# Optimization experiments

Hardware: AMD Instinct MI355X
Metric: run time of the kernel (lower is better)

The kernel has to match this reference:

```python
"""One post-norm (DeepNorm) hybrid encoder layer with parallel head groups.

Inputs:
  x         (BATCH, SEQ, D_MODEL) float32  token states
  mem       (BATCH, N_MEM, D_MODEL) float32  fixed memory tokens
  positions (BATCH, SEQ) int32  absolute token positions (rotary)
  + per-layer parameters stacked on a leading DEPTH axis.
Output: (BATCH, SEQ, D_MODEL).

Layer: h <- LayerNorm(alpha*h + W_out concat_g[ RMSNorm_g(mixer_g) * SiLU(gate_g) ])
with head groups: A = bidirectional dilated sliding-window attention (3 dilation
patterns merged by softmax denominators, partial rotary), B = multi-head latent
attention (low-rank q / kv, decoupled rotary key), M = cross-attention into mem.
"""
import jax, jax.numpy as jnp
from jax import lax
import numpy as np

D_MODEL = 1024
BATCH = 16
SEQ = 2048
DEPTH = 1

D_MIX = 2 * D_MODEL
A_HEADS = 16
A_HEAD_DIM = 64
A_WIDTH = A_HEADS * A_HEAD_DIM
A_ROT_DIM = A_HEAD_DIM // 4
DILATED_PATTERNS = ((128, 1), (512, 4), (2048, 16))
MLA_HEADS = 8
MLA_Q_RANK = 256
MLA_KV_RANK = 128
MLA_NOPE_DIM = 64
MLA_ROPE_DIM = 32
MLA_V_DIM = 64
MLA_WIDTH = MLA_HEADS * MLA_V_DIM
N_MEM = 256
MEM_HEADS = 4
MEM_HEAD_DIM = 128
MEM_WIDTH = MEM_HEADS * MEM_HEAD_DIM

ROPE_THETA = 500000.0
Q_BLOCK = 128
NORM_EPS = 1e-5
NEG_INF = -1e30
DEEPNORM_ALPHA = (2 * DEPTH) ** 0.25
DEEPNORM_BETA = (8 * DEPTH) ** -0.25

IN_SPLITS = (A_WIDTH, A_WIDTH, A_WIDTH, A_WIDTH,
             MLA_Q_RANK, MLA_KV_RANK, MLA_ROPE_DIM, MLA_WIDTH,
             MEM_WIDTH, MEM_WIDTH)
D_IN = sum(IN_SPLITS)


def _layer_norm(x, g, b):
    xf = x.astype(jnp.float32)
    mu = jnp.mean(xf, axis=-1, keepdims=True)
    var = jnp.mean(jnp.square(xf - mu), axis=-1, keepdims=True)
    return ((xf - mu) * lax.rsqrt(var + NORM_EPS) * g.astype(jnp.float32) + b.astype(jnp.float32)).astype(x.dtype)


def _rms_norm(x, g, out_dtype):
    xf = x.astype(jnp.float32)
    ms = jnp.mean(jnp.square(xf), axis=-1, keepdims=True)
    return (xf * lax.rsqrt(ms + NORM_EPS) * g.astype(jnp.float32)).astype(out_dtype)


def _rope(x, pos):
    """Rotate-half rotary on all of x's last dim. x: (B,S,H,R), pos: (B,S)."""
    r = x.shape[-1]
    inv_freq = ROPE_THETA ** (-(jnp.arange(0, r, 2, dtype=jnp.float32) / r))
    ang = pos.astype(jnp.float32)[..., None] * inv_freq
    cos, sin = jnp.cos(ang)[:, :, None, :], jnp.sin(ang)[:, :, None, :]
    xf = x.astype(jnp.float32)
    x1, x2 = xf[..., : r // 2], xf[..., r // 2:]
    return jnp.concatenate([x1 * cos - x2 * sin, x2 * cos + x1 * sin], axis=-1).astype(x.dtype)


def _partial_rope(x, pos):
    return jnp.concatenate([_rope(x[..., :A_ROT_DIM], pos), x[..., A_ROT_DIM:]], axis=-1)


def _window_attn(q, k, v, n_side):
    """Centred sliding window (|offset| <= n_side) via banded blocks of n_side queries.
    q,k: (N,L,H,E), v: (N,L,H,Ev). Returns normalised output (N,L,H,Ev) and lse (N,L,H)."""
    n, length, h, e = q.shape
    blk = n_side
    nb = -(-length // blk)
    pad = nb * blk - length
    qb = jnp.pad(q, ((0, 0), (0, pad), (0, 0), (0, 0))).reshape(n, nb, blk, h, e).astype(jnp.float32)

    def bands(t):
        tb = jnp.pad(t, ((0, 0), (blk, pad + blk), (0, 0), (0, 0))).reshape(n, nb + 2, blk, h, t.shape[-1])
        return jnp.concatenate([tb[:, :-2], tb[:, 1:-1], tb[:, 2:]], axis=2).astype(jnp.float32)

    kb, vb = bands(k), bands(v)
    qpos = jnp.arange(nb)[:, None] * blk + jnp.arange(blk)[None, :]
    kpos = (jnp.arange(nb)[:, None] - 1) * blk + jnp.arange(3 * blk)[None, :]
    off = kpos[:, None, :] - qpos[:, :, None]
    valid = (jnp.abs(off) <= n_side) & (kpos[:, None, :] >= 0) & (kpos[:, None, :] < length)
    s = jnp.einsum('nbqhe,nbkhe->nbhqk', qb, kb) * (e ** -0.5)
    s = jnp.where(valid[None, :, None], s, NEG_INF)
    m = jnp.max(s, axis=-1, keepdims=True)
    p = jnp.exp(s - m)
    den = jnp.sum(p, axis=-1, keepdims=True)
    o = jnp.einsum('nbhqk,nbkhe->nbqhe', p / den, vb).reshape(n, nb * blk, h, vb.shape[-1])[:, :length]
    lse = (m + jnp.log(den))[..., 0]
    lse = lse.transpose(0, 1, 3, 2).reshape(n, nb * blk, h)[:, :length]
    return o, lse


def _dilated_attention(q, k, v):
    """LongNet-style mixture of dilations, bidirectional. q,k,v: (B,S,H,E)."""
    b, s, h, e = q.shape
    outs, lses = [], []
    for window, dil in DILATED_PATTERNS:
        n_side = window // (2 * dil)
        length = s // dil

        def to_sub(t):
            return t.reshape(b, length, dil, h, t.shape[-1]).transpose(0, 2, 1, 3, 4).reshape(b * dil, length, h, t.shape[-1])

        o, lse = _window_attn(to_sub(q), to_sub(k), to_sub(v), n_side)
        outs.append(o.reshape(b, dil, length, h, e).transpose(0, 2, 1, 3, 4).reshape(b, s, h, e))
        lses.append(lse.reshape(b, dil, length, h).transpose(0, 2, 1, 3).reshape(b, s, h))
    w = jax.nn.softmax(jnp.stack(lses, axis=0), axis=0)
    return jnp.einsum('gbsh,gbshe->bshe', w, jnp.stack(outs, axis=0))


def _mla_attention(q_nope, q_rope, k_nope, k_rope, v):
    """Dense bidirectional MLA, swept over query blocks.
    q_nope,k_nope: (B,S,H,Dn); q_rope: (B,S,H,Dr); k_rope: (B,S,Dr) shared; v: (B,S,H,Dv)."""
    b, s, h, _ = q_nope.shape
    scale = (MLA_NOPE_DIM + MLA_ROPE_DIM) ** -0.5
    nq = s // Q_BLOCK
    kn, kr, vf = k_nope.astype(jnp.float32), k_rope.astype(jnp.float32), v.astype(jnp.float32)

    def blocks(t):
        return t.reshape((b, nq, Q_BLOCK) + t.shape[2:]).swapaxes(0, 1)

    def one_block(args):
        qn, qr = args
        sc = (jnp.einsum('bqhe,bkhe->bhqk', qn.astype(jnp.float32), kn)
              + jnp.einsum('bqhr,bkr->bhqk', qr.astype(jnp.float32), kr)) * scale
        p = jax.nn.softmax(sc, axis=-1)
        return jnp.einsum('bhqk,bkhe->bqhe', p, vf)

    o = lax.map(one_block, (blocks(q_nope), blocks(q_rope)))
    return o.swapaxes(0, 1).reshape(b, s, h, v.shape[-1])


def _memory_attention(q, k, v):
    """q: (B,S,H,E); k,v: (B,M,H,E); no positions on memory."""
    sc = jnp.einsum('bshe,bmhe->bhsm', q.astype(jnp.float32), k.astype(jnp.float32)) * (q.shape[-1] ** -0.5)
    p = jax.nn.softmax(sc, axis=-1)
    return jnp.einsum('bhsm,bmhe->bshe', p, v.astype(jnp.float32))


def _hybrid_layer(h, pos, mem, w_in, g_cq, g_ckv, w_uq, w_ukv, w_mem_kv,
                  g_out_a, g_out_b, g_out_m, w_out, g_post, b_post):
    b, s, _ = h.shape
    dt = h.dtype
    idx = [int(i) for i in np.cumsum(IN_SPLITS)[:-1]]
    proj = h @ w_in
    a_q, a_k, a_v, a_g, c_q, c_kv, b_kr, b_g, m_q, m_g = jnp.split(proj, idx, axis=-1)

    hd = (b, s, A_HEADS, A_HEAD_DIM)
    y_a = _dilated_attention(_partial_rope(a_q.reshape(hd), pos),
                             _partial_rope(a_k.reshape(hd), pos),
                             a_v.reshape(hd)).reshape(b, s, A_WIDTH)

    q = (_rms_norm(c_q, g_cq, dt) @ w_uq).reshape(b, s, MLA_HEADS, MLA_NOPE_DIM + MLA_ROPE_DIM)
    q_nope, q_rope = q[..., :MLA_NOPE_DIM], _rope(q[..., MLA_NOPE_DIM:], pos)
    kv = (_rms_norm(c_kv, g_ckv, dt) @ w_ukv).reshape(b, s, MLA_HEADS, MLA_NOPE_DIM + MLA_V_DIM)
    k_nope, v = kv[..., :MLA_NOPE_DIM], kv[..., MLA_NOPE_DIM:]
    k_rope = _rope(b_kr[:, :, None, :], pos)[:, :, 0]
    y_b = _mla_attention(q_nope, q_rope, k_nope, k_rope, v).reshape(b, s, MLA_WIDTH)

    mkv = mem @ w_mem_kv
    mk = mkv[..., :MEM_WIDTH].reshape(b, -1, MEM_HEADS, MEM_HEAD_DIM)
    mv = mkv[..., MEM_WIDTH:].reshape(b, -1, MEM_HEADS, MEM_HEAD_DIM)
    y_m = _memory_attention(m_q.reshape(b, s, MEM_HEADS, MEM_HEAD_DIM), mk, mv).reshape(b, s, MEM_WIDTH)

    y = jnp.concatenate([_rms_norm(y_a, g_out_a, dt) * jax.nn.silu(a_g),
                         _rms_norm(y_b, g_out_b, dt) * jax.nn.silu(b_g),
                         _rms_norm(y_m, g_out_m, dt) * jax.nn.silu(m_g)], axis=-1)
    sub = y @ w_out
    return _layer_norm(DEEPNORM_ALPHA * h + sub, g_post, b_post)


def setup_inputs(seed: int = 0) -> dict:
    key = jax.random.key(seed)
    ks = jax.random.split(key, 20)
    f32 = jnp.float32

    def nrm(k, shape, fan_in, scale=1.0):
        return jax.random.normal(k, shape, f32) * (fan_in ** -0.5) * scale

    def gain(k, shape):
        return 1.0 + 0.02 * jax.random.normal(k, shape, f32)

    x = jax.random.normal(ks[0], (BATCH, SEQ, D_MODEL), f32)
    mem = jax.random.normal(ks[1], (BATCH, N_MEM, D_MODEL), f32)
    offsets = jax.random.randint(ks[2], (BATCH, 1), 0, 4096, dtype=jnp.int32)
    positions = offsets + jnp.arange(SEQ, dtype=jnp.int32)[None, :]
    return {
        "x": x,
        "mem": mem,
        "positions": positions,
        "g_emb": gain(ks[3], (D_MODEL,)),
        "b_emb": 0.02 * jax.random.normal(ks[4], (D_MODEL,), f32),
        "w_in": nrm(ks[5], (DEPTH, D_MODEL, D_IN), D_MODEL),
        "g_cq": gain(ks[6], (DEPTH, MLA_Q_RANK)),
        "g_ckv": gain(ks[7], (DEPTH, MLA_KV_RANK)),
        "w_uq": nrm(ks[8], (DEPTH, MLA_Q_RANK, MLA_HEADS * (MLA_NOPE_DIM + MLA_ROPE_DIM)), MLA_Q_RANK),
        "w_ukv": nrm(ks[9], (DEPTH, MLA_KV_RANK, MLA_HEADS * (MLA_NOPE_DIM + MLA_V_DIM)), MLA_KV_RANK),
        "w_mem_kv": nrm(ks[10], (DEPTH, D_MODEL, 2 * MEM_WIDTH), D_MODEL),
        "g_out_a": gain(ks[11], (DEPTH, A_WIDTH)),
        "g_out_b": gain(ks[12], (DEPTH, MLA_WIDTH)),
        "g_out_m": gain(ks[13], (DEPTH, MEM_WIDTH)),
        "w_out": nrm(ks[14], (DEPTH, D_MIX, D_MODEL), D_MIX, DEEPNORM_BETA),
        "g_post": gain(ks[15], (DEPTH, D_MODEL)),
        "b_post": 0.02 * jax.random.normal(ks[16], (DEPTH, D_MODEL), f32),
    }


def reference(x, mem, positions, g_emb, b_emb, w_in, g_cq, g_ckv, w_uq, w_ukv, w_mem_kv,
              g_out_a, g_out_b, g_out_m, w_out, g_post, b_post):
    h = _layer_norm(x, g_emb, b_emb)
    for l in range(DEPTH):
        h = _hybrid_layer(h, positions, mem, w_in[l], g_cq[l], g_ckv[l], w_uq[l], w_ukv[l], w_mem_kv[l],
                          g_out_a[l], g_out_b[l], g_out_m[l], w_out[l], g_post[l], b_post[l])
    return h
```

## Files before the change

kernel.hip:

```cpp
#include <hip/hip_runtime.h>
#include <hip/hip_cooperative_groups.h>
#include <cstdio>
#include <cstdint>
namespace cg = cooperative_groups;

#define LAS __attribute__((address_space(3)))
#define DI __device__ __forceinline__
typedef unsigned short bf16_t;
typedef short bf16x8 __attribute__((ext_vector_type(8)));
typedef short s16x4 __attribute__((ext_vector_type(4)));
typedef float f32x4 __attribute__((ext_vector_type(4)));
typedef float f32x2 __attribute__((ext_vector_type(2)));
typedef float f32x16 __attribute__((ext_vector_type(16)));
typedef unsigned u32x4 __attribute__((ext_vector_type(4)));
typedef unsigned u32x2 __attribute__((ext_vector_type(2)));
typedef __bf16 bf16x2_t __attribute__((ext_vector_type(2)));

constexpr int BATCH = 16, SEQ = 2048, DM = 1024, T = BATCH * SEQ, NMEM = 256;
constexpr int NP = 6144;
constexpr int C_AQ = 0, C_AK = 1024, C_AV = 2048, C_AG = 3072, C_BG = 4096, C_MG = 4608, C_MQ = 5120, C_CQ = 5632, C_CKV = 5888, C_KR = 6016;
constexpr float EPS = 1e-5f;
constexpr float LOG2E = 1.4426950408889634f;
constexpr float ALPHA = 1.189207115002721f;
constexpr float NEGBIG = -1e30f;

constexpr size_t MiB = 1u << 20;
constexpr size_t WS_PROJ = 0, WS_KVB = 384 * MiB, WS_WIN = 448 * MiB, WS_WOUT = 460 * MiB, WS_WMEM = 464 * MiB, WS_WUQ = 466 * MiB, WS_WUKV = 467 * MiB,
                 WS_MEMB = 468 * MiB, WS_MKV = 476 * MiB, WS_ROPEA = 484 * MiB, WS_ROPEB = 486 * MiB, WS_XSTAT = 490 * MiB, WS_SSQQ = 491 * MiB, WS_SSQKV = 492 * MiB,
                 WS_SSQY = 493 * MiB, WS_PSTAT = 497 * MiB, WS_BAR = 501 * MiB, WS_END = 502 * MiB;
constexpr size_t OUT_H = 0, OUT_QB = 64 * MiB;

constexpr int LDS_BYTES = 155648;
constexpr int NTHREADS = 512;

DI unsigned cvtpk(float lo, float hi) { f32x2 v = {lo, hi}; bf16x2_t b = __builtin_convertvector(v, bf16x2_t); return __builtin_bit_cast(unsigned, b); }
DI float bf2f(unsigned short u) { return __builtin_bit_cast(float, (unsigned)u << 16); }
DI float wave_sum(float v) {
#pragma unroll
    for (int o = 1; o < 64; o <<= 1) v += __shfl_xor(v, o);
    return v;
}
DI float fast_exp2(float x) { return __builtin_amdgcn_exp2f(x); }
DI float silu(float g) { return g * __builtin_amdgcn_rcpf(1.0f + fast_exp2(-g * LOG2E)); }

namespace pg8 {
constexpr int BM = 256, BK = 64, HALF = 128, HTB = HALF * BK * 2, STAGE_BYTES = 8 * HTB, NXCD = 8, WGM = 8;
__host__ __device__ __forceinline__ int lds_byte(int r, int c) { const int st = (r >> 4) * 2 + (c >> 5), rr = r & 15, cc = c & 31, ob = rr * 64 + cc * 2; return st * 1024 + (ob ^ (((ob >> 9) & 1) << 5)); }
__host__ __device__ __forceinline__ void stage_rc(int b, int& R, int& C) { const int st = b / 1024, sb = b % 1024, swz = sb ^ (((sb >> 9) & 1) << 5); R = (st >> 1) * 16 + swz / 64; C = (st & 1) * 32 + (swz % 64) / 2; }
__host__ __device__ __forceinline__ int perm32(int rho) { const int n = rho >> 4, i = rho & 15; return 8 * (i >> 2) + 4 * n + (i & 3); }

struct Unit { int pm, pn; };
struct Gemm { const bf16_t* A; const bf16_t* Bt; int lda, ldb, K; };

struct StaticOrder {
    int nM, nN, nwg, G, c;
    __device__ void init(int M, int N, int G_, int c_) { nM = M / BM; nN = N / BM; nwg = nM * nN; G = G_; c = c_; }
    __device__ bool next(int i, Unit& u) const {
        const long L = (long)i * G + c; if (L >= nwg) return false;
        int wgid = (int)L; { const int q = nwg / NXCD, r = nwg % NXCD, xcd = wgid % NXCD, off = wgid / NXCD; wgid = (xcd < r ? xcd * (q + 1) : r * (q + 1) + (xcd - r) * q) + off; }
        const int nig = WGM * nN, gid = wgid / nig, fm = gid * WGM, gsz = (nM - fm) < WGM ? (nM - fm) : WGM;
        u.pm = fm + ((wgid % nig) % gsz); u.pn = (wgid % nig) / gsz; return true;
    }
};

template <class Epi, bool HOOK>
DI void gemm_phase(LAS unsigned char* lds, const Gemm g, const StaticOrder& S, const Epi& E) {
    int tid_ = threadIdx.x; asm volatile("" : "+v"(tid_));
    const int tid = tid_, wid = __builtin_amdgcn_readfirstlane(tid >> 6), lane = tid & 63, wr = wid >> 2, wc = wid & 3, fr = lane & 15, fq = lane >> 4;
    const int K = g.K, nt = K / BK;
    unsigned voffA[2], voffB[2];
#pragma unroll
    for (int i = 0; i < 2; ++i) { int R, C; stage_rc(tid * 16 + i * 8192, R, C); const int Rb = (R & ~31) + perm32(R & 31);
        voffA[i] = (unsigned)(R * g.lda + C) * 2u; voffB[i] = (unsigned)(Rb * g.ldb + C) * 2u; }
    const size_t kstep = (size_t)(BK * 2);
    const size_t hstepA = (size_t)HALF * g.lda * 2, hstepB = (size_t)HALF * g.ldb * 2;
    const size_t tstepA = 2 * hstepA, tstepB = 2 * hstepB;
    const unsigned ldsw = (unsigned)wid * 1024u;
    const int aoff = lds_byte(wr * 64 + fr, fq * 8), boff = lds_byte(wc * 32 + fr, fq * 8);
#define PG8_SA(b, h) (((b) * 2 + (h)) * HTB)
#define PG8_SB(b, h) ((4 + (b) * 2 + (h)) * HTB)
#define PG8_STAGE(bufoff, gbase, voff) do { _Pragma("unroll") for (int _i = 0; _i < 2; ++_i) \
        __builtin_amdgcn_global_load_lds((const unsigned*)((const char*)(gbase) + (voff)[_i]), (LAS unsigned*)(lds + (bufoff) + ldsw + _i * 8192), 16, 0, 0); } while (0)
#define PG8_LDA(dst, b, h) do { _Pragma("unroll") for (int m = 0; m < 4; ++m) _Pragma("unroll") for (int k = 0; k < 2; ++k) dst[m][k] = *(const LAS bf16x8*)(lds + PG8_SA(b, h) + aoff + m * 2048 + k * 1024); } while (0)
#define PG8_LDB(dst, b, h) do { _Pragma("unroll") for (int n = 0; n < 2; ++n) _Pragma("unroll") for (int k = 0; k < 2; ++k) dst[n][k] = *(const LAS bf16x8*)(lds + PG8_SB(b, h) + boff + n * 2048 + k * 1024); } while (0)
#define PG8_MMA(ai, bj, At, Bt) do { __builtin_amdgcn_s_setprio(1); _Pragma("unroll") for (int m = 0; m < 4; ++m) _Pragma("unroll") for (int n = 0; n < 2; ++n) _Pragma("unroll") for (int k = 0; k < 2; ++k) \
        acc[ai][bj][m][n] = __builtin_amdgcn_mfma_f32_16x16x32_bf16(Bt[n][k], At[m][k], acc[ai][bj][m][n], 0, 0, 0); __builtin_amdgcn_s_setprio(0); } while (0)
#define PG8_WAIT_V(n) asm volatile("s_waitcnt vmcnt(" #n ")" ::: "memory")
#define PG8_WAIT_L(n) asm volatile("s_waitcnt lgkmcnt(" #n ")" ::: "memory")
#define PG8_BAR __builtin_amdgcn_s_barrier()
#define PG8_SCHED __builtin_amdgcn_sched_barrier(0)
    Unit cur, nxt; int ui = 0;
    if (!S.next(0, cur)) return;
    f32x4 acc[2][2][4][2];
#pragma unroll
    for (int a = 0; a < 2; ++a)
#pragma unroll
        for (int b = 0; b < 2; ++b)
#pragma unroll
            for (int m = 0; m < 4; ++m)
#pragma unroll
                for (int n = 0; n < 2; ++n) acc[a][b][m][n] = (f32x4){0.f, 0.f, 0.f, 0.f};
    bf16x8 At[4][2], B0[2][2], B1[2][2];
    const char* cA = (const char*)g.A + (size_t)cur.pm * tstepA; const char* cB = (const char*)g.Bt + (size_t)cur.pn * tstepB;
    PG8_STAGE(PG8_SB(0, 0), cB, voffB); PG8_STAGE(PG8_SB(0, 1), cB + hstepB, voffB); PG8_STAGE(PG8_SA(0, 0), cA, voffA); PG8_STAGE(PG8_SA(0, 1), cA + hstepA, voffA);
    if (wr == 1) PG8_BAR;
    PG8_WAIT_V(2); PG8_BAR;
    PG8_STAGE(PG8_SB(1, 0), cB + kstep, voffB); PG8_STAGE(PG8_SA(1, 0), cA + kstep, voffA); PG8_STAGE(PG8_SB(1, 1), cB + hstepB + kstep, voffB);
    PG8_WAIT_V(6); PG8_BAR;
    for (;;) {
        const bool has_next = S.next(ui + 1, nxt);
        const char* nA = has_next ? (const char*)g.A + (size_t)nxt.pm * tstepA : cA; const char* nB = has_next ? (const char*)g.Bt + (size_t)nxt.pn * tstepB : cB;
#pragma unroll 1
        for (int t = 0; t < nt; t += 2) {
            const bool last = (t == nt - 2);
            const char* a1 = cA + (size_t)(t + 1) * kstep;
            const char* a2 = last ? nA : cA + (size_t)(t + 2) * kstep; const char* b2 = last ? nB : cB + (size_t)(t + 2) * kstep;
            const char* a3 = a2 + kstep; const char* b3 = b2 + kstep;
            if constexpr (HOOK) { if (t == 16 || t == 24) E.hook(acc, ui, t, wr, fr); }
            PG8_LDB(B0, 0, 0); PG8_LDB(B1, 0, 1); PG8_SCHED; PG8_LDA(At, 0, 0); PG8_STAGE(PG8_SA(1, 1), a1 + hstepA, voffA);
            PG8_WAIT_V(8); PG8_WAIT_L(0); PG8_BAR; PG8_MMA(0, 0, At, B0); PG8_MMA(0, 1, At, B1); PG8_BAR; PG8_SCHED;
            PG8_LDA(At, 0, 1); PG8_STAGE(PG8_SB(0, 0), b2, voffB); PG8_STAGE(PG8_SB(0, 1), b2 + hstepB, voffB); PG8_STAGE(PG8_SA(0, 0), a2, voffA);
            PG8_WAIT_V(8); PG8_WAIT_L(0); PG8_BAR; PG8_MMA(1, 0, At, B0); PG8_MMA(1, 1, At, B1); PG8_BAR; PG8_SCHED;
            PG8_LDB(B0, 1, 0); PG8_LDB(B1, 1, 1); PG8_SCHED; PG8_LDA(At, 1, 0); PG8_STAGE(PG8_SA(0, 1), a2 + hstepA, voffA);
            PG8_WAIT_V(8); PG8_WAIT_L(0); PG8_BAR; PG8_MMA(0, 0, At, B0); PG8_MMA(0, 1, At, B1); PG8_BAR; PG8_SCHED;
            PG8_LDA(At, 1, 1); PG8_STAGE(PG8_SB(1, 0), b3, voffB); PG8_STAGE(PG8_SB(1, 1), b3 + hstepB, voffB); PG8_STAGE(PG8_SA(1, 0), a3, voffA);
            PG8_WAIT_V(8); PG8_WAIT_L(0); PG8_BAR; PG8_MMA(1, 0, At, B0); PG8_MMA(1, 1, At, B1); PG8_BAR; PG8_SCHED;
        }
        if (wr == 0) PG8_BAR;
        E(acc, cur, ui, wr, wc, fr, fq);
        if (!has_next) break;
#pragma unroll
        for (int a = 0; a < 2; ++a)
#pragma unroll
            for (int b = 0; b < 2; ++b)
#pragma unroll
                for (int m = 0; m < 4; ++m)
#pragma unroll
                    for (int n = 0; n < 2; ++n) acc[a][b][m][n] = (f32x4){0.f, 0.f, 0.f, 0.f};
        cur = nxt; cA = nA; cB = nB; ++ui;
        if (wr == 1) PG8_BAR;
    }
    PG8_WAIT_V(0);
    PG8_BAR;
#undef PG8_SA
#undef PG8_SB
#undef PG8_STAGE
#undef PG8_LDA
#undef PG8_LDB
#undef PG8_MMA
#undef PG8_WAIT_V
#undef PG8_WAIT_L
#undef PG8_BAR
#undef PG8_SCHED
}
}
using pg8::Unit;

DI void rope4(f32x4& v0, f32x4& v1, const f32x4 cs0, const f32x4 cs1) {
    f32x4 a = v0, b = v1;
    v0[0] = a[0] * cs0[0] - a[1] * cs0[1]; v0[1] = a[1] * cs0[0] + a[0] * cs0[1];
    v0[2] = a[2] * cs0[2] - a[3] * cs0[3]; v0[3] = a[3] * cs0[2] + a[2] * cs0[3];
    v1[0] = b[0] * cs1[0] - b[1] * cs1[1]; v1[1] = b[1] * cs1[0] + b[0] * cs1[1];
    v1[2] = b[2] * cs1[2] - b[3] * cs1[3]; v1[3] = b[3] * cs1[2] + b[2] * cs1[3];
}
DI void store8(bf16_t* p, const f32x4 v0, const f32x4 v1) {
    u32x4 w; w.x = cvtpk(v0[0], v0[1]); w.y = cvtpk(v0[2], v0[3]); w.z = cvtpk(v1[0], v1[1]); w.w = cvtpk(v1[2], v1[3]);
    *(u32x4*)p = w;
}

struct EpiProj {
    bf16_t* O; const float* ropeA; const float* ropeB; float* ssqq; float* ssqkv;
    DI void hook(f32x4 (&)[2][2][4][2], int, int, int, int) const {}
    DI void operator()(const f32x4 (&acc)[2][2][4][2], const Unit& u, int ui, int wr, int wc, int fr, int fq) const {
        const int row0 = u.pm * 256 + wr * 64 + fr, col0 = u.pn * 256 + wc * 32 + 8 * fq;
        const bool rA = (u.pn < 8) && ((wc & 1) == 0) && (fq < 2);
        const bool rB = (u.pn == 23) && (wc == 0);
        const bool sq = (u.pn >= 22);
#pragma unroll
        for (int ai = 0; ai < 2; ++ai)
#pragma unroll
            for (int m = 0; m < 4; ++m) {
                const int row = row0 + ai * 128 + m * 16;
                f32x4 ca0, ca1, cb0, cb1;
                if (rA) { ca0 = *(const f32x4*)(ropeA + (size_t)row * 16 + 8 * fq); ca1 = *(const f32x4*)(ropeA + (size_t)row * 16 + 8 * fq + 4); }
                if (rB) { cb0 = *(const f32x4*)(ropeB + (size_t)row * 32 + 8 * fq); cb1 = *(const f32x4*)(ropeB + (size_t)row * 32 + 8 * fq + 4); }
                float s0 = 0.f, s1 = 0.f;
#pragma unroll
                for (int bj = 0; bj < 2; ++bj) {
                    f32x4 v0 = acc[ai][bj][m][0], v1 = acc[ai][bj][m][1];
                    const float q = (v0[0] * v0[0] + v0[1] * v0[1]) + (v0[2] * v0[2] + v0[3] * v0[3]) + (v1[0] * v1[0] + v1[1] * v1[1]) + (v1[2] * v1[2] + v1[3] * v1[3]);
                    if (bj == 0) s0 = q; else s1 = q;
                    if (rA) rope4(v0, v1, ca0, ca1);
                    if (rB && bj == 1) rope4(v0, v1, cb0, cb1);
                    store8(O + (size_t)row * NP + col0 + bj * 128, v0, v1);
                }
                if (sq) {
                    float s = (u.pn == 22) ? (s0 + s1) : s0;
                    s += __shfl_xor(s, 16); s += __shfl_xor(s, 32);
                    if (fq == 0) { float* d = (u.pn == 22) ? ssqq : ssqkv; d[(size_t)row * 4 + wc] = s; }
                }
            }
    }
};
struct EpiQ {
    bf16_t* O; const float* ropeB; const float* ssqq;
    DI void hook(f32x4 (&)[2][2][4][2], int, int, int, int) const {}
    DI void operator()(const f32x4 (&acc)[2][2][4][2], const Unit& u, int ui, int wr, int wc, int fr, int fq) const {
        const int row0 = u.pm * 256 + wr * 64 + fr, col0 = u.pn * 256 + wc * 32 + 8 * fq;
#pragma unroll
        for (int ai = 0; ai < 2; ++ai)
#pragma unroll
            for (int m = 0; m < 4; ++m) {
                const int row = row0 + ai * 128 + m * 16;
                const f32x4 sq = *(const f32x4*)(ssqq + (size_t)row * 4);
                const float rs = __builtin_amdgcn_rsqf(((sq[0] + sq[1]) + (sq[2] + sq[3])) * (1.0f / 256.0f) + EPS);
#pragma unroll
                for (int bj = 0; bj < 2; ++bj) {
                    f32x4 v0 = acc[ai][bj][m][0] * rs, v1 = acc[ai][bj][m][1] * rs;
                    const int cg0 = u.pn * 256 + bj * 128 + wc * 32;
                    if ((cg0 % 96) == 64) { const f32x4 cb0 = *(const f32x4*)(ropeB + (size_t)row * 32 + 8 * fq), cb1 = *(const f32x4*)(ropeB + (size_t)row * 32 + 8 * fq + 4); rope4(v0, v1, cb0, cb1); }
                    store8(O + (size_t)row * 768 + col0 + bj * 128, v0, v1);
                }
                asm volatile("" ::: "memory");
            }
    }
};
struct EpiKV {
    bf16_t* O; const float* ssqkv;
    DI void hook(f32x4 (&)[2][2][4][2], int, int, int, int) const {}
    DI void operator()(const f32x4 (&acc)[2][2][4][2], const Unit& u, int ui, int wr, int wc, int fr, int fq) const {
        const int row0 = u.pm * 256 + wr * 64 + fr, col0 = u.pn * 256 + wc * 32 + 8 * fq;
#pragma unroll
        for (int ai = 0; ai < 2; ++ai)
#pragma unroll
            for (int m = 0; m < 4; ++m) {
                const int row = row0 + ai * 128 + m * 16;
                const f32x4 sq = *(const f32x4*)(ssqkv + (size_t)row * 4);
                const float rs = __builtin_amdgcn_rsqf(((sq[0] + sq[1]) + (sq[2] + sq[3])) * (1.0f / 128.0f) + EPS);
#pragma unroll
                for (int bj = 0; bj < 2; ++bj) store8(O + (size_t)row * 1024 + col0 + bj * 128, acc[ai][bj][m][0] * rs, acc[ai][bj][m][1] * rs);
                asm volatile("" ::: "memory");
            }
    }
};
struct EpiPlain {
    bf16_t* O; int ldc;
    DI void hook(f32x4 (&)[2][2][4][2], int, int, int, int) const {}
    DI void operator()(const f32x4 (&acc)[2][2][4][2], const Unit& u, int ui, int wr, int wc, int fr, int fq) const {
        const int row0 = u.pm * 256 + wr * 64 + fr, col0 = u.pn * 256 + wc * 32 + 8 * fq;
#pragma unroll
        for (int ai = 0; ai < 2; ++ai)
#pragma unroll
            for (int m = 0; m < 4; ++m) {
                const int row = row0 + ai * 128 + m * 16;
#pragma unroll
                for (int bj = 0; bj < 2; ++bj) store8(O + (size_t)row * ldc + col0 + bj * 128, acc[ai][bj][m][0], acc[ai][bj][m][1]);
            }
    }
};
struct EpiOut {
    bf16_t* stage; const bf16_t* hb; float* pstat;
    const LAS f32x4* rtab;
    DI void hook(f32x4 (&acc)[2][2][4][2], int ui, int t, int wr, int fr) const {
#pragma unroll
        for (int ai = 0; ai < 2; ++ai)
#pragma unroll
            for (int m = 0; m < 4; ++m) {
                const f32x4 r = rtab[ui * 256 + ai * 128 + wr * 64 + m * 16 + fr];
                const float f = (t == 16) ? r[0] : r[1];
#pragma unroll
                for (int bj = 0; bj < 2; ++bj) { acc[ai][bj][m][0] = acc[ai][bj][m][0] * f; acc[ai][bj][m][1] = acc[ai][bj][m][1] * f; }
            }
    }
    DI void operator()(const f32x4 (&acc)[2][2][4][2], const Unit& u, int ui, int wr, int wc, int fr, int fq) const {
        const int col0 = u.pn * 256 + wc * 32 + 8 * fq;
#pragma unroll
        for (int ai = 0; ai < 2; ++ai)
#pragma unroll
            for (int m = 0; m < 4; ++m) {
                const int rl = ai * 128 + wr * 64 + m * 16 + fr, row = u.pm * 256 + rl;
                const float rsm = rtab[ui * 256 + rl][2];
                float s = 0.f, q = 0.f;
#pragma unroll
                for (int bj = 0; bj < 2; ++bj) {
                    const u32x4 hw = *(const u32x4*)(hb + (size_t)row * DM + col0 + bj * 128);
                    const f32x4 h0 = {__builtin_bit_cast(float, hw.x << 16), __builtin_bit_cast(float, hw.x & 0xffff0000u), __builtin_bit_cast(float, hw.y << 16), __builtin_bit_cast(float, hw.y & 0xffff0000u)};
                    const f32x4 h1 = {__builtin_bit_cast(float, hw.z << 16), __builtin_bit_cast(float, hw.z & 0xffff0000u), __builtin_bit_cast(float, hw.w << 16), __builtin_bit_cast(float, hw.w & 0xffff0000u)};
                    const f32x4 v0 = acc[ai][bj][m][0] * rsm + h0 * ALPHA, v1 = acc[ai][bj][m][1] * rsm + h1 * ALPHA;
                    store8(stage + (size_t)row * NP + col0 + bj * 128, v0, v1);
                    s += ((v0[0] + v0[1]) + (v0[2] + v0[3])) + ((v1[0] + v1[1]) + (v1[2] + v1[3]));
                    q += ((v0[0] * v0[0] + v0[1] * v0[1]) + (v0[2] * v0[2] + v0[3] * v0[3])) + ((v1[0] * v1[0] + v1[1] * v1[1]) + (v1[2] * v1[2] + v1[3] * v1[3]));
                }
                s += __shfl_xor(s, 16); s += __shfl_xor(s, 32); q += __shfl_xor(q, 16); q += __shfl_xor(q, 32);
                if (fq == 0) *(f32x2*)(pstat + ((size_t)row * 16 + u.pn * 4 + wc) * 2) = (f32x2){s, q};
            }
    }
};

DI float xhalf_max(float x) { float a = x, b = x; asm volatile("s_nop 1\n\tv_permlane32_swap_b32 %0, %1" : "+v"(a), "+v"(b)); return fmaxf(a, b); }
#define MFMA32(a, b, c) __builtin_amdgcn_mfma_f32_32x32x16_bf16((a), (b), (c), 0, 0, 0)
DI int crow(int reg, int h) { return (reg & 3) + 8 * (reg >> 2) + 4 * h; }
DI s16x4 vtr(const LAS char* p) { return __builtin_bit_cast(s16x4, __builtin_amdgcn_ds_read_tr16_b64_v4i16((LAS s16x4*)p)); }
DI bf16x8 pack8(const f32x16& x, int s) {
    u32x4 p; p.x = cvtpk(x[8 * s], x[8 * s + 1]); p.y = cvtpk(x[8 * s + 2], x[8 * s + 3]); p.z = cvtpk(x[8 * s + 4], x[8 * s + 5]); p.w = cvtpk(x[8 * s + 6], x[8 * s + 7]);
    return __builtin_bit_cast(bf16x8, p);
}
DI float max16(const f32x16& s) {
    float a = fmaxf(fmaxf(s[0], s[1]), fmaxf(s[2], s[3])), b = fmaxf(fmaxf(s[4], s[5]), fmaxf(s[6], s[7]));
    float c = fmaxf(fmaxf(s[8], s[9]), fmaxf(s[10], s[11])), d = fmaxf(fmaxf(s[12], s[13]), fmaxf(s[14], s[15]));
    return fmaxf(fmaxf(a, b), fmaxf(c, d));
}


template <int DV>
DI void epi_rows(LAS float* buf, const f32x16* o, float inv, bf16_t* gy0  , int gp, float* ssq0, int lane) {
    constexpr int P = DV + 4, CH = DV / 8, RPI = 64 / CH, NIT = 32 / RPI;
    const int r32 = lane & 31, h = lane >> 5;
#pragma unroll
    for (int d = 0; d < DV / 32; ++d)
#pragma unroll
        for (int g = 0; g < 4; ++g) *(LAS f32x4*)(buf + r32 * P + 32 * d + 8 * g + 4 * h) = (f32x4){o[d][4 * g] * inv, o[d][4 * g + 1] * inv, o[d][4 * g + 2] * inv, o[d][4 * g + 3] * inv};
    asm volatile("" ::: "memory");
    const int c = lane % CH, q0 = lane / CH;
#pragma unroll
    for (int i = 0; i < NIT; ++i) {
        const int q = q0 + RPI * i;
        const f32x4 a0 = *(const LAS f32x4*)(buf + q * P + 8 * c), a1 = *(const LAS f32x4*)(buf + q * P + 8 * c + 4);
        bf16_t* gy = gy0 + (size_t)q * gp + 8 * c;
        const u32x4 gw = *(const u32x4*)gy;
        float sq = (a0[0] * a0[0] + a0[1] * a0[1]) + (a0[2] * a0[2] + a0[3] * a0[3]) + (a1[0] * a1[0] + a1[1] * a1[1]) + (a1[2] * a1[2] + a1[3] * a1[3]);
#pragma unroll
        for (int m = 1; m < CH; m <<= 1) sq += __shfl_xor(sq, m);
        u32x4 ow;
        ow.x = cvtpk(a0[0] * silu(__builtin_bit_cast(float, gw.x << 16)), a0[1] * silu(__builtin_bit_cast(float, gw.x & 0xffff0000u)));
        ow.y = cvtpk(a0[2] * silu(__builtin_bit_cast(float, gw.y << 16)), a0[3] * silu(__builtin_bit_cast(float, gw.y & 0xffff0000u)));
        ow.z = cvtpk(a1[0] * silu(__builtin_bit_cast(float, gw.z << 16)), a1[1] * silu(__builtin_bit_cast(float, gw.z & 0xffff0000u)));
        ow.w = cvtpk(a1[2] * silu(__builtin_bit_cast(float, gw.w << 16)), a1[3] * silu(__builtin_bit_cast(float, gw.w & 0xffff0000u)));
        *(u32x4*)gy = ow;
        if (c == 0) ssq0[(size_t)q * 32] = sq;
    }
    asm volatile("" ::: "memory");
}

template <int DQK, int D1, int DV, int QT>
DI void attn_dense_unit(LAS char* lds, const bf16_t* q, int qp, const bf16_t* k1, int k1p, const bf16_t* k2, int k2p, const bf16_t* v, int vp, int nkeys,
                        bf16_t* gate_y, int gp, float* ssq  ) {
    constexpr int KP = DQK * 2 + 16, VP = DV * 2 + (DV == 64 ? 16 : 32);
    constexpr int KT = 64 * KP, VT = 64 * VP, BUF = KT + VT;
    constexpr int KCH = DQK / 8, VCH = DV / 8, NKC = 64 * KCH, NVC = 64 * VCH;
    constexpr int KI = (NKC + NTHREADS - 1) / NTHREADS, VI = (NVC + NTHREADS - 1) / NTHREADS;
    constexpr int NKS = DQK / 16, NDT = DV / 32;
    int tid_ = threadIdx.x; asm volatile("" : "+v"(tid_));
    const int tid = tid_, lane = tid & 63, w = __builtin_amdgcn_readfirstlane(tid >> 6), r32 = lane & 31, h = lane >> 5;
    bf16x8 qf[QT][NKS];
#pragma unroll
    for (int qt = 0; qt < QT; ++qt) { const bf16_t* qr = q + (size_t)((w * QT + qt) * 32 + r32) * qp + 8 * h;
#pragma unroll
      for (int s = 0; s < NKS; ++s) qf[qt][s] = *(const bf16x8*)(qr + 16 * s); }
    u32x4 kreg[KI], vreg[VI];
    auto load_regs = [&](int t) {
#pragma unroll
        for (int i = 0; i < KI; ++i) { const int c = tid + i * NTHREADS; if (NKC % NTHREADS == 0 || c < NKC) { const int r = c / KCH, j = c % KCH; const size_t row = (size_t)(t * 64 + r);
            kreg[i] = (j * 8 < D1) ? *(const u32x4*)(k1 + row * k1p + j * 8) : *(const u32x4*)(k2 + row * k2p + (j * 8 - D1)); } }
#pragma unroll
        for (int i = 0; i < VI; ++i) { const int c = tid + i * NTHREADS; if (NVC % NTHREADS == 0 || c < NVC) { const int r = c / VCH, j = c % VCH; vreg[i] = *(const u32x4*)(v + (size_t)(t * 64 + r) * vp + j * 8); } }
    };
    auto store_lds = [&](int b) {
        LAS char* kb = lds + b * BUF; LAS char* vb = kb + KT;
#pragma unroll
        for (int i = 0; i < KI; ++i) { const int c = tid + i * NTHREADS; if (NKC % NTHREADS == 0 || c < NKC) { const int r = c / KCH, j = c % KCH; *(LAS u32x4*)(kb + r * KP + j * 16) = kreg[i]; } }
#pragma unroll
        for (int i = 0; i < VI; ++i) { const int c = tid + i * NTHREADS; if (NVC % NTHREADS == 0 || c < NVC) { const int r = c / VCH, j = c % VCH; *(LAS u32x4*)(vb + r * VP + j * 16) = vreg[i]; } }
    };
    f32x16 o[QT][NDT]; float mrun[QT], lrun[QT];
#pragma unroll
    for (int qt = 0; qt < QT; ++qt) { mrun[qt] = NEGBIG; lrun[qt] = 0.f;
#pragma unroll
        for (int d = 0; d < NDT; ++d)
#pragma unroll
            for (int i = 0; i < 16; ++i) o[qt][d][i] = 0.f; }
    const int i16 = lane & 15, tq = i16 >> 2, tp = i16 & 3, blk = (lane >> 4) & 1;
    const int voff = (4 * h + tq) * VP + (16 * blk + 4 * tp) * 2;
    const int NT = nkeys / 64;
    load_regs(0); store_lds(0);
#pragma unroll
    for (int qt = 0; qt < QT; ++qt)
#pragma unroll
        for (int s = 0; s < NKS; ++s) asm volatile("" : "+v"(qf[qt][s]));
    __syncthreads();
    for (int t = 0; t < NT; ++t) {
        if (t + 1 < NT) load_regs(t + 1);
        const LAS char* kb = lds + (t & 1) * BUF; const LAS char* vb = kb + KT;
#pragma unroll
        for (int sub = 0; sub < 2; ++sub) {
            f32x16 sc[QT];
#pragma unroll
            for (int qt = 0; qt < QT; ++qt)
#pragma unroll
                for (int i = 0; i < 16; ++i) sc[qt][i] = 0.f;
            __builtin_amdgcn_s_setprio(1);
#pragma unroll
            for (int s = 0; s < NKS; ++s) {
                const bf16x8 a0 = *(const LAS bf16x8*)(kb + (32 * sub + r32) * KP + (16 * s + 8 * h) * 2);
#pragma unroll
                for (int qt = 0; qt < QT; ++qt) sc[qt] = MFMA32(a0, qf[qt][s], sc[qt]);
            }
            __builtin_amdgcn_s_setprio(0);
            bf16x8 pb[QT][2];
#pragma unroll
            for (int qt = 0; qt < QT; ++qt) {
                float mx = max16(sc[qt]); mx = xhalf_max(mx);
                const float mnew = fmaxf(mrun[qt], mx);
                if (__builtin_amdgcn_ballot_w64(mnew > mrun[qt]) != 0ull) {
                    const float alpha = fast_exp2(mrun[qt] - mnew); lrun[qt] = lrun[qt] * alpha;
#pragma unroll
                    for (int d = 0; d < NDT; ++d) o[qt][d] = o[qt][d] * alpha;
                }
                mrun[qt] = mnew;
                float rs = 0.f;
#pragma unroll
                for (int i = 0; i < 16; ++i) { sc[qt][i] = fast_exp2(sc[qt][i] - mnew); rs += sc[qt][i]; }
                lrun[qt] = lrun[qt] + rs;
                pb[qt][0] = pack8(sc[qt], 0); pb[qt][1] = pack8(sc[qt], 1);
            }
#pragma unroll
            for (int ks = 0; ks < 2; ++ks) {
                const LAS char* vr = vb + voff + (32 * sub + 16 * ks) * VP;
#pragma unroll
                for (int d = 0; d < NDT; ++d) {
                    const s16x4 lo = vtr(vr + d * 64), hi = vtr(vr + 8 * VP + d * 64);
                    const bf16x8 va = __builtin_shufflevector(lo, hi, 0, 1, 2, 3, 4, 5, 6, 7);
#pragma unroll
                    for (int qt = 0; qt < QT; ++qt) o[qt][d] = MFMA32(va, pb[qt][ks], o[qt][d]);
                }
            }
        }
        if (t + 1 < NT) store_lds((t + 1) & 1);
        __syncthreads();
    }
#pragma unroll
    for (int qt = 0; qt < QT; ++qt) {
        const float ltot = lrun[qt] + __shfl_xor(lrun[qt], 32), inv = 1.0f / ltot;
        const int row0 = (w * QT + qt) * 32;
        epi_rows<DV>((LAS float*)(lds + w * (32 * (DV + 4) * 4)), o[qt], inv, gate_y + (size_t)row0 * gp, gp, ssq + (size_t)row0 * 32, lane);
    }
    __syncthreads();
}

constexpr int A_OSTP = 64;
DI int a_swz(int row, int chunk) { return ((chunk ^ row ^ (row >> 4)) & 15) * 4; }
constexpr int A_ML_OFF = 256 * A_OSTP * 4, A_VW_OFF = A_ML_OFF + 2048, A_VP = 144, A_VWB = 2 * 32 * A_VP;
struct APf { u32x4 kc[4], vc[4]; bf16x8 qf[4]; };
template <int DIL> DI void a_geom(int P0, int w, int r32, int& qpos, int& kb0) {
    if (DIL == 16) { const int cls = w + 8 * (r32 >> 4); qpos = P0 + cls + 16 * (r32 & 15); kb0 = 0; }
    else if (DIL == 4) { const int base = P0 + 128 * (w >> 2) + (w & 3); qpos = base + 4 * r32; kb0 = base - 256; }
    else { const int base = P0 + 32 * w; qpos = base + r32; kb0 = base - 64; }
}
template <int DIL> DI int a_kbase(int w, int kb0, int i) { if (DIL == 16) return (w + 8 * (i >> 2)) + 512 * (i & 3); else return kb0 + DIL * 32 * i; }
DI int a_clamp(int p) { return p < 0 ? 0 : (p > SEQ - 1 ? SEQ - 1 : p); }
template <int DIL> DI void a_issue_kv(APf& pf, const bf16_t* prow, int kb, int lane) {
    const int kbs = __builtin_amdgcn_readfirstlane(((unsigned)kb < (unsigned)SEQ) ? kb : 0);
    const char* sb = (const char*)(prow + (size_t)kbs * NP);
#pragma unroll
    for (int j = 0; j < 4; ++j) { const int c = lane + 64 * j, r = c >> 3, ch = c & 7; const unsigned vo = (unsigned)(DIL * r * NP + 8 * ch) * 2u;
        pf.kc[j] = *(const u32x4*)(sb + vo + C_AK * 2); pf.vc[j] = *(const u32x4*)(sb + vo + C_AV * 2); }
}
template <int DIL> DI void a_first_issue(APf& pf, const bf16_t* prow, int P0, int w, int lane) {
    const int r32 = lane & 31, h = lane >> 5; int qpos, kb0; a_geom<DIL>(P0, w, r32, qpos, kb0);
    const bf16_t* qr = prow + (size_t)qpos * NP + C_AQ + 8 * h;
#pragma unroll
    for (int s = 0; s < 4; ++s) pf.qf[s] = *(const bf16x8*)(qr + 16 * s);
    a_issue_kv<DIL>(pf, prow, a_kbase<DIL>(w, kb0, 0), lane);
}
template <int DIL, int PASS, class NextFn>
DI void attnA_pass(LAS char* lds, const bf16_t* prow  , float* ssq  , int P0, int w, int lane_, APf& pf, NextFn next_issue) {
    int lane = lane_; asm volatile("" : "+v"(lane));
    const int r32 = lane & 31, h = lane >> 5;
    int qpos, kb0; constexpr int NSUB = (DIL == 16) ? 8 : 5;
    a_geom<DIL>(P0, w, r32, qpos, kb0);
    const int qloc = qpos - P0;
    LAS float* ost = (LAS float*)lds; LAS float* ml = (LAS float*)(lds + A_ML_OFF); LAS char* vw = lds + A_VW_OFF + w * A_VWB;
    f32x16 o[2]; float mrun, lrun;
    if (PASS == 0) {
#pragma unroll
        for (int d = 0; d < 2; ++d)
#pragma unroll
            for (int i = 0; i < 16; ++i) o[d][i] = 0.f;
        mrun = NEGBIG; lrun = 0.f;
    } else {
#pragma unroll
        for (int d = 0; d < 2; ++d)
#pragma unroll
            for (int g = 0; g < 4; ++g) { const f32x4 t4 = *(const LAS f32x4*)(ost + qloc * A_OSTP + a_swz(qloc, 8 * d + 2 * g + h)); o[d][4 * g] = t4[0]; o[d][4 * g + 1] = t4[1]; o[d][4 * g + 2] = t4[2]; o[d][4 * g + 3] = t4[3]; }
        const f32x2 mlv = *(const LAS f32x2*)(ml + qloc * 2); mrun = mlv[0]; lrun = (h == 0) ? mlv[1] : 0.f;
    }
    auto kbase_of = [&](int i) -> int { return a_kbase<DIL>(w, kb0, i); };
    LAS char* kw = vw; LAS char* vw2 = vw + 32 * A_VP;
    auto issue = [&](int i) { a_issue_kv<DIL>(pf, prow, kbase_of(i), lane); };
    auto vstore = [&]() {
#pragma unroll
        for (int j = 0; j < 4; ++j) { const int c = lane + 64 * j, r = c >> 3, ch = c & 7; *(LAS u32x4*)(kw + r * A_VP + ch * 16) = pf.kc[j]; *(LAS u32x4*)(vw2 + r * A_VP + ch * 16) = pf.vc[j]; }
        asm volatile("" ::: "memory");
    };
    const int i16 = lane & 15, tq = i16 >> 2, tp = i16 & 3, blk = (lane >> 4) & 1;
    const int voff = (4 * h + tq) * A_VP + (16 * blk + 4 * tp) * 2;
    const int koff = r32 * A_VP + 16 * h;
    APf pb2;
    a_issue_kv<DIL>(pb2, prow, kbase_of(1), lane);
    auto vstoreB = [&]() {
#pragma unroll
        for (int j = 0; j < 4; ++j) { const int c = lane + 64 * j, r = c >> 3, ch = c & 7; *(LAS u32x4*)(kw + r * A_VP + ch * 16) = pb2.kc[j]; *(LAS u32x4*)(vw2 + r * A_VP + ch * 16) = pb2.vc[j]; }
        asm volatile("" ::: "memory");
    };
    bf16x8 qf[4];
#pragma unroll
    for (int s = 0; s < 4; ++s) qf[s] = pf.qf[s];
    auto compute = [&](int i) {
        const int kb = kbase_of(i);
        bool live;
        if (DIL == 16) { const int t0 = 32 * (i & 3), b16 = P0 >> 4; live = (t0 + 31 >= b16 - 64) && (t0 <= b16 + 79); }
        else live = (unsigned)kb < (unsigned)SEQ;
        if (live) {
        f32x16 st;
#pragma unroll
        for (int j = 0; j < 16; ++j) st[j] = 0.f;
#pragma unroll
        for (int s = 0; s < 4; ++s) { const bf16x8 ka = *(const LAS bf16x8*)(kw + koff + 32 * s); st = MFMA32(ka, qf[s], st); }
        if (DIL == 16) {
            const bool cm = ((i >> 2) == (r32 >> 4));
            const int jq = (P0 >> 4) + (r32 & 15);
            const int tt = cm ? (32 * (i & 3) + 4 * h - jq + 64) : 0x40000000;
#pragma unroll
            for (int j = 0; j < 16; ++j) st[j] = ((unsigned)(tt + ((j & 3) + 8 * (j >> 2))) <= 128u) ? st[j] : NEGBIG;
        } else if (i == 0) {
#pragma unroll
            for (int j = 0; j < 16; ++j) st[j] = (crow(j, h) >= r32) ? st[j] : NEGBIG;
        } else if (i == 4) {
#pragma unroll
            for (int j = 0; j < 16; ++j) st[j] = (crow(j, h) <= r32) ? st[j] : NEGBIG;
        }
        float mx = max16(st); mx = xhalf_max(mx);
        const float mnew = fmaxf(mrun, mx);
        if (__builtin_amdgcn_ballot_w64(mnew > mrun) != 0ull) { const float alpha = fast_exp2(mrun - mnew); lrun = lrun * alpha; o[0] = o[0] * alpha; o[1] = o[1] * alpha; }
        mrun = mnew;
        float rs = 0.f;
#pragma unroll
        for (int j = 0; j < 16; ++j) { st[j] = fast_exp2(st[j] - mnew); rs += st[j]; }
        lrun = lrun + rs;
#pragma unroll
        for (int ks = 0; ks < 2; ++ks) {
            const bf16x8 pb = pack8(st, ks);
            const LAS char* vr = vw2 + voff + (16 * ks) * A_VP;
#pragma unroll
            for (int d = 0; d < 2; ++d) {
                const s16x4 lo = vtr(vr + d * 64), hi = vtr(vr + 8 * A_VP + d * 64);
                const bf16x8 va = __builtin_shufflevector(lo, hi, 0, 1, 2, 3, 4, 5, 6, 7);
                o[d] = MFMA32(va, pb, o[d]);
            }
        }
        }
        asm volatile("" ::: "memory");
    };
    vstore();
#pragma unroll
    for (int s = 0; s < 4; ++s) asm volatile("" : "+v"(qf[s]));
    if (2 < NSUB) issue(2);
    compute(0);
#pragma unroll 1
    for (int i = 1; i < NSUB; i += 2) {
        vstoreB(); if (i + 2 < NSUB) a_issue_kv<DIL>(pb2, prow, kbase_of(i + 2), lane); compute(i);
        if (i + 1 < NSUB) { vstore(); if (i + 3 < NSUB) issue(i + 3); compute(i + 1); }
    }
    next_issue();
    if (PASS < 2) {
#pragma unroll
        for (int d = 0; d < 2; ++d)
#pragma unroll
            for (int g = 0; g < 4; ++g) *(LAS f32x4*)(ost + qloc * A_OSTP + a_swz(qloc, 8 * d + 2 * g + h)) = (f32x4){o[d][4 * g], o[d][4 * g + 1], o[d][4 * g + 2], o[d][4 * g + 3]};
        const float ltot = lrun + __shfl_xor(lrun, 32);
        if (h == 0) *(LAS f32x2*)(ml + qloc * 2) = (f32x2){mrun, ltot};
    } else {
        const float ltot = lrun + __shfl_xor(lrun, 32), inv = 1.0f / ltot;
        const int q0pos = qpos - r32;
        epi_rows<64>((LAS float*)vw, o, inv, (bf16_t*)prow + (size_t)q0pos * NP + C_AG, NP, ssq + (size_t)q0pos * 32, lane);
    }
}

DI int win_dst(int n, float& scale) {
    scale = 1.0f;
    if (n < 2048) { const int d = n & 63, base = n - d; if (n < 1024) scale = 0.125f * LOG2E; return base + (d < 16 ? ((d & 7) * 2 + (d >> 3)) : d); }
    if (n < 4096) return n;
    if (n < 4352) return C_CQ + (n - 4096);
    if (n < 4480) return C_CKV + (n - 4352);
    if (n < 4512) { const int d = n - 4480; return C_KR + ((d & 15) * 2 + (d >> 4)); }
    if (n < 5024) return C_BG + (n - 4512);
    if (n < 5536) { scale = 0.08838834764831845f * LOG2E; return C_MQ + (n - 5024); }
    return C_MG + (n - 5536);
}
template <int MODE>
DI void tr_item(const float* W, int K, int N, bf16_t* WT, const float* g0, const float* g1, const float* g2, LAS float* scr, int item, int lane) {
    const int nblk = N / 32, kb = item / nblk, nb = item % nblk, k0 = 64 * kb, n0 = 32 * nb;
    float wv[32];
#pragma unroll
    for (int i = 0; i < 32; ++i) { const int kk = 2 * i + (lane >> 5); wv[i] = W[(size_t)(k0 + kk) * N + n0 + (lane & 31)]; }
#pragma unroll
    for (int i = 0; i < 32; ++i) { const int kk = 2 * i + (lane >> 5); scr[kk * 33 + (lane & 31)] = wv[i]; }
    asm volatile("s_waitcnt lgkmcnt(0)" ::: "memory");
    const int c = lane & 7;
    float gk[8];
#pragma unroll
    for (int e = 0; e < 8; ++e) { const int k = k0 + 8 * c + e;
        if (MODE == 1 || MODE == 2) gk[e] = g0[k];
        else if (MODE == 4) gk[e] = (k < 1024) ? g0[k] : (k < 1536 ? g1[k - 1024] : g2[k - 1536]);
        else gk[e] = 1.0f; }
#pragma unroll
    for (int j = 0; j < 4; ++j) {
        const int nl = (lane >> 3) + 8 * j, n = n0 + nl; float sc = 1.0f; int dst = n;
        if (MODE == 0) dst = win_dst(n, sc);
        if (MODE == 1) { const int hd = n / 96, d = n % 96; sc = 0.10206207261596575f * LOG2E; if (d >= 64) { const int r = d - 64; dst = hd * 96 + 64 + ((r & 15) * 2 + (r >> 4)); } }
        const LAS float* s = scr + (8 * c) * 33 + nl;
        u32x4 o4; o4.x = cvtpk(s[0 * 33] * gk[0] * sc, s[1 * 33] * gk[1] * sc); o4.y = cvtpk(s[2 * 33] * gk[2] * sc, s[3 * 33] * gk[3] * sc);
        o4.z = cvtpk(s[4 * 33] * gk[4] * sc, s[5 * 33] * gk[5] * sc); o4.w = cvtpk(s[6 * 33] * gk[6] * sc, s[7 * 33] * gk[7] * sc);
        *(u32x4*)(WT + (size_t)dst * K + k0 + 8 * c) = o4;
    }
    asm volatile("s_waitcnt lgkmcnt(0)" ::: "memory");
}

__constant__ double INVF_A[8] = {1.0, 0.19390103887252767, 0.037597612875247145, 0.007290216193692821, 0.0014135804504232794, 0.00027409471785274054, 5.3147250536566735e-05, 1.0305307092165658e-05};
__constant__ double INVF_B[16] = {1.0, 0.44034195675670255, 0.19390103887252767, 0.08538276288621138, 0.037597612875247145, 0.016555806424970463, 0.007290216193692821, 0.0032101880639213203,
                                  0.0014135804504232794, 0.0006224587813827168, 0.00027409471785274054, 0.00012069540440475095, 5.3147250536566735e-05, 2.3402964294289857e-05, 1.0305307092165658e-05, 4.537859090181327e-06};


#define XB_TMO      128
#define XB_XCNT(j)  (256  + 64 * (j))
#define XB_XSUB(j)  (1280 + 64 * (j))
#define XB_XGEN(j)  (2304 + 64 * (j))
#define XB_TOP      3328
#define XB_TOPGEN   3392
#define XCD_BAR_WORDS 3456
#define XB_SPIN_CAP (1u << 18)
DI unsigned xb_ld(unsigned* p)              { return __hip_atomic_load(p, __ATOMIC_RELAXED, __HIP_MEMORY_SCOPE_AGENT); }
DI unsigned xb_add(unsigned* p, unsigned v) { return __hip_atomic_fetch_add(p, v, __ATOMIC_RELAXED, __HIP_MEMORY_SCOPE_AGENT); }
DI unsigned xb_xcc_id() { return (unsigned)__builtin_amdgcn_s_getreg((3 << 11) | 20) & 0xFu; }
#define XB_SPIN(cond, bar) do { unsigned _sp = 0; while (cond) { __builtin_amdgcn_s_sleep(1); \
    if ((++_sp & 255u) == 0u) { if (xb_ld(&(bar)[XB_TMO])) break; if (_sp > XB_SPIN_CAP) { atomicAdd(&(bar)[XB_TMO], 1u); break; } } } } while (0)
struct XcdBarrier { unsigned* bar; unsigned x; volatile LAS unsigned* st; };
DI XcdBarrier xcd_barrier_post(unsigned* bar, volatile LAS unsigned* st) {
    XcdBarrier b; b.bar = bar; b.x = xb_xcc_id(); b.st = st;
    if (threadIdx.x == 0) (void)xb_add(&bar[XB_XCNT(b.x)], 1u);
    return b;
}
DI void xcd_barrier_complete(unsigned* bar, unsigned x, unsigned& nloc, unsigned& nx) {
    const unsigned G = gridDim.x * gridDim.y * gridDim.z;
    unsigned sum, cnt, mine, sp = 0u;
    for (;;) {
        sum = 0u; cnt = 0u; mine = 0u;
#pragma unroll
        for (unsigned j = 0; j < 16; ++j) { const unsigned c = xb_ld(&bar[XB_XCNT(j)]); sum += c; cnt += (c > 0u) ? 1u : 0u; mine = (j == x) ? c : mine; }
        if (sum == G) break;
        __builtin_amdgcn_s_sleep(1);
        if ((++sp & 255u) == 0u) { if (xb_ld(&bar[XB_TMO])) break; if (sp > XB_SPIN_CAP) { atomicAdd(&bar[XB_TMO], 1u); break; } }
    }
    nloc = mine > 0u ? mine : 1u; nx = cnt > 0u ? cnt : 1u;
}
DI void xcd_barrier(const XcdBarrier& b) {
    asm volatile("s_waitcnt vmcnt(0)" ::: "memory");
    __syncthreads();
    if (threadIdx.x == 0) {
        unsigned* bar = b.bar;
        __builtin_amdgcn_s_waitcnt(0);
        unsigned nloc = b.st[0], nx = b.st[1];
        if (nloc == 0u) { xcd_barrier_complete(bar, b.x, nloc, nx); b.st[0] = nloc; b.st[1] = nx; }
        const unsigned old = xb_add(&bar[XB_XSUB(b.x)], 1u);
        const unsigned gen = old / nloc;
        if (old + 1u == (gen + 1u) * nloc) {
            __builtin_amdgcn_fence(__ATOMIC_RELEASE, "agent");
            asm volatile("s_waitcnt vmcnt(0)" ::: "memory");
            const unsigned og = xb_add(&bar[XB_TOP], 1u);
            const unsigned tg = og / nx;
            if (og + 1u == (tg + 1u) * nx) xb_add(&bar[XB_TOPGEN], 1u);
            else XB_SPIN(xb_ld(&bar[XB_TOPGEN]) == tg, bar);
            __builtin_amdgcn_fence(__ATOMIC_ACQUIRE, "agent");
            xb_add(&bar[XB_XGEN(b.x)], 1u);
            asm volatile("s_waitcnt vmcnt(0)" ::: "memory");
        } else {
            XB_SPIN(xb_ld(&bar[XB_XGEN(b.x)]) == gen, bar);
            __builtin_amdgcn_fence(__ATOMIC_ACQUIRE, "agent");
            asm volatile("s_waitcnt vmcnt(0)" ::: "memory");
        }
    }
    __syncthreads();
}

struct Args {
    const float* x; const float* mem; const int* pos; const float* g_emb; const float* b_emb; const float* w_in; const float* g_cq; const float* g_ckv;
    const float* w_uq; const float* w_ukv; const float* w_mem_kv; const float* g_out_a; const float* g_out_b; const float* g_out_m; const float* w_out;
    const float* g_post; const float* b_post; float* out; unsigned char* ws; int ph_lo, ph_hi;
};

__global__ void __launch_bounds__(NTHREADS, 2) fwd_mega(Args a) {
    extern __shared__ __attribute__((aligned(16))) unsigned char lds_raw[];
    LAS unsigned char* lds = (LAS unsigned char*)lds_raw;
    cg::grid_group grid = cg::this_grid();
    const int tid = threadIdx.x, lane = tid & 63, wave = __builtin_amdgcn_readfirstlane(tid >> 6);
    const int G = gridDim.x, bx = blockIdx.x;
    const int gw = bx * 8 + wave, NGW = G * 8;
    unsigned char* ws = a.ws;
    bf16_t* PROJ = (bf16_t*)(ws + WS_PROJ); bf16_t* KVB = (bf16_t*)(ws + WS_KVB); bf16_t* WIN = (bf16_t*)(ws + WS_WIN); bf16_t* WOUT = (bf16_t*)(ws + WS_WOUT);
    bf16_t* WMEM = (bf16_t*)(ws + WS_WMEM); bf16_t* WUQ = (bf16_t*)(ws + WS_WUQ); bf16_t* WUKV = (bf16_t*)(ws + WS_WUKV); bf16_t* MEMB = (bf16_t*)(ws + WS_MEMB);
    bf16_t* MKV = (bf16_t*)(ws + WS_MKV); float* ROPEA = (float*)(ws + WS_ROPEA); float* ROPEB = (float*)(ws + WS_ROPEB); float* XSTAT = (float*)(ws + WS_XSTAT);
    float* SSQQ = (float*)(ws + WS_SSQQ); float* SSQKV = (float*)(ws + WS_SSQKV); float* SSQY = (float*)(ws + WS_SSQY); float* PSTAT = (float*)(ws + WS_PSTAT);
    bf16_t* H = (bf16_t*)((unsigned char*)a.out + OUT_H); bf16_t* QB = (bf16_t*)((unsigned char*)a.out + OUT_QB);
    const int lo = a.ph_lo, hi = a.ph_hi;
    volatile LAS unsigned* xst = (volatile LAS unsigned*)(lds + LDS_BYTES - 64);
    if (tid < 2) xst[tid] = 0u;
    __syncthreads();
    const XcdBarrier xbar = xcd_barrier_post((unsigned*)(ws + WS_BAR), xst);
#ifndef PH_MASK
#define PH_MASK 63
#endif
#define IN(k) (((PH_MASK >> (k)) & 1) && lo <= (k) && (k) < hi)
#define SEAM(k) do { if (IN(k) && IN((k) + 1)) { if (lo < 0) grid.sync(); else xcd_barrier(xbar); } } while (0)
#ifndef DUP_MASK
#define DUP_MASK 0
#endif
#define REPS(k) ((((DUP_MASK) >> (k)) & 1) + 1)

    if (IN(0)) for (int rep = 0; rep < REPS(0); ++rep) { if (rep) grid.sync();
        LAS float* scr = (LAS float*)(lds + wave * 16384);
        constexpr int I_IN = (1024 / 64) * (6048 / 32), I_UQ = (256 / 64) * (768 / 32), I_UKV = (128 / 64) * (1024 / 32), I_MEM = (1024 / 64) * (1024 / 32), I_OUT = (2048 / 64) * (1024 / 32);
        constexpr int NITEMS = I_IN + I_UQ + I_UKV + I_MEM + I_OUT;
        for (int it = gw; it < NITEMS; it += NGW) {
            int r = it;
            if (r < I_IN) { tr_item<0>(a.w_in, 1024, 6048, WIN, nullptr, nullptr, nullptr, scr, r, lane); continue; } r -= I_IN;
            if (r < I_UQ) { tr_item<1>(a.w_uq, 256, 768, WUQ, a.g_cq, nullptr, nullptr, scr, r, lane); continue; } r -= I_UQ;
            if (r < I_UKV) { tr_item<2>(a.w_ukv, 128, 1024, WUKV, a.g_ckv, nullptr, nullptr, scr, r, lane); continue; } r -= I_UKV;
            if (r < I_MEM) { tr_item<3>(a.w_mem_kv, 1024, 1024, WMEM, nullptr, nullptr, nullptr, scr, r, lane); continue; } r -= I_MEM;
            tr_item<4>(a.w_out, 2048, 1024, WOUT, a.g_out_a, a.g_out_b, a.g_out_m, scr, r, lane);
        }
        for (int i = bx * NTHREADS + tid; i < 96 * 1024 / 8; i += G * NTHREADS) *(u32x4*)(WIN + (size_t)6048 * 1024 + (size_t)i * 8) = (u32x4){0u, 0u, 0u, 0u};
        {
            f32x4 gg[4], bb[4];
#pragma unroll
            for (int j = 0; j < 4; ++j) { gg[j] = *((const f32x4*)a.g_emb + lane + 64 * j); bb[j] = *((const f32x4*)a.b_emb + lane + 64 * j); }
            f32x4 nx[4];
            if (gw < T) {
#pragma unroll
                for (int j = 0; j < 4; ++j) nx[j] = *((const f32x4*)(a.x + (size_t)gw * DM) + lane + 64 * j);
            }
            for (int m = gw; m < T; m += NGW) {
                f32x4 v[4]; float s = 0.f;
#pragma unroll
                for (int j = 0; j < 4; ++j) { v[j] = nx[j]; s += (v[j][0] + v[j][1]) + (v[j][2] + v[j][3]); }
                if (m + NGW < T) {
#pragma unroll
                    for (int j = 0; j < 4; ++j) nx[j] = *((const f32x4*)(a.x + (size_t)(m + NGW) * DM) + lane + 64 * j);
                }
                const float mean = wave_sum(s) * (1.f / DM); float s2 = 0.f;
#pragma unroll
                for (int j = 0; j < 4; ++j) { v[j] = v[j] - mean; s2 += (v[j][0] * v[j][0] + v[j][1] * v[j][1]) + (v[j][2] * v[j][2] + v[j][3] * v[j][3]); }
                const float rstd = 1.0f / sqrtf(wave_sum(s2) * (1.f / DM) + EPS);
                if (lane == 0) *(f32x2*)(XSTAT + (size_t)m * 2) = (f32x2){mean, rstd};
#pragma unroll
                for (int j = 0; j < 4; ++j) {
                    const f32x4 y = v[j] * rstd * gg[j] + bb[j];
                    u32x2 o2; o2.x = cvtpk(y[0], y[1]); o2.y = cvtpk(y[2], y[3]);
                    *((u32x2*)(H + (size_t)m * DM) + lane + 64 * j) = o2;
                }
            }
        }
        for (int m = gw; m < BATCH * NMEM; m += NGW) {
#pragma unroll
            for (int j = 0; j < 4; ++j) { const f32x4 y = *((const f32x4*)(a.mem + (size_t)m * DM) + lane + 64 * j); u32x2 o2; o2.x = cvtpk(y[0], y[1]); o2.y = cvtpk(y[2], y[3]); *((u32x2*)(MEMB + (size_t)m * DM) + lane + 64 * j) = o2; }
        }
        for (int i = bx * NTHREADS + tid; i < T * 24; i += G * NTHREADS) {
            const int t = i / 24, j = i % 24;
            const double p = (double)a.pos[t];
            const double ang = p * (j < 8 ? INVF_A[j] : INVF_B[j - 8]);
            double rev = ang * 0.15915494309189535; rev = rev - floor(rev);
            const float fr = (float)rev;
            const float cs = __builtin_amdgcn_cosf(fr), sn = __builtin_amdgcn_sinf(fr);
            float* d = (j < 8) ? (ROPEA + (size_t)t * 16 + 2 * j) : (ROPEB + (size_t)t * 32 + 2 * (j - 8));
            *(f32x2*)d = (f32x2){cs, sn};
        }
    }
    SEAM(0);
#ifdef EXTRA_SYNC
    for (int e = 0; e < EXTRA_SYNC; ++e) grid.sync();
#endif

    if (IN(1)) for (int rep = 0; rep < REPS(1); ++rep) { if (rep) grid.sync();
        pg8::Gemm g{H, WIN, DM, DM, DM}; pg8::StaticOrder S; S.init(T, NP, G, bx);
        EpiProj E{PROJ, ROPEA, ROPEB, SSQQ, SSQKV};
        pg8::gemm_phase<EpiProj, false>(lds, g, S, E);
    }
    SEAM(1);

    if (IN(2)) for (int rep = 0; rep < REPS(2); ++rep) { if (rep) grid.sync();
#ifndef P2_MASK
#define P2_MASK 7
#endif
        if (P2_MASK & 1) { pg8::Gemm g{PROJ + C_CQ, WUQ, NP, 256, 256}; pg8::StaticOrder S; S.init(T, 768, G, bx); EpiQ E{QB, ROPEB, SSQQ}; pg8::gemm_phase<EpiQ, false>(lds, g, S, E); }
        if (P2_MASK & 2) { pg8::Gemm g{PROJ + C_CKV, WUKV, NP, 128, 128}; pg8::StaticOrder S; S.init(T, 1024, G, bx); EpiKV E{KVB, SSQKV}; pg8::gemm_phase<EpiKV, false>(lds, g, S, E); }
        if (P2_MASK & 4) { pg8::Gemm g{MEMB, WMEM, DM, DM, DM}; pg8::StaticOrder S; S.init(BATCH * NMEM, 1024, G, (bx + 64) % G); EpiPlain E{MKV, 1024}; pg8::gemm_phase<EpiPlain, false>(lds, g, S, E); }
    }
    SEAM(2);

    if (IN(3)) {
        constexpr int U_B = BATCH * 8 * 4, U_A = BATCH * 16 * 8, U_M = BATCH * 4 * 8;
        const bool xcdmap = (G % 8 == 0);
        auto unit_of = [&](int it_) -> int {
            if (xcdmap) { const int L = it_ * (G >> 3) + (bx >> 3), g = (L >> 3) * 8 + (bx & 7); return (g >= (U_B + U_A + U_M) / 8) ? -1 : g * 8 + (L & 7); }
            const int u_ = bx + it_ * G; return (u_ >= U_B + U_A + U_M) ? -1 : u_;
        };
        for (int it = 0;; ++it) {
            const int u = unit_of(it); if (u < 0) break;
#ifndef ATT_MASK
#define ATT_MASK 7
#endif
            if (u < U_B) { if (ATT_MASK & 1) {
                const int b = u / 32, hd = (u >> 2) & 7, qb = u & 3; const size_t r0 = (size_t)b * SEQ, rq = r0 + qb * 512;
                attn_dense_unit<96, 64, 64, 2>((LAS char*)lds, QB + rq * 768 + hd * 96, 768, KVB + r0 * 1024 + hd * 128, 1024, PROJ + r0 * NP + C_KR, NP,
                                            KVB + r0 * 1024 + hd * 128 + 64, 1024, SEQ, PROJ + rq * NP + C_BG + hd * 64, NP, SSQY + rq * 32 + 16 + hd);
            } } else if (u < U_B + U_A) { if (ATT_MASK & 2) {
                APf pf;
                { const int v = u - U_B; a_first_issue<16>(pf, PROJ + (size_t)(v / 128) * SEQ * NP + ((v >> 3) & 15) * 64, (v & 7) * 256, wave, lane); }
                for (;;) {
                    const int ucur = unit_of(it);
                    const int v = ucur - U_B, b = v / 128, hd = (v >> 3) & 15, blk = v & 7; const int P0 = blk * 256;
                    const bf16_t* prow = PROJ + (size_t)b * SEQ * NP + hd * 64;
                    float* ssqa = SSQY + (size_t)b * SEQ * 32 + hd;
                    attnA_pass<16, 0>((LAS char*)lds, prow, ssqa, P0, wave, lane, pf, [&]() { a_first_issue<4>(pf, prow, P0, wave, lane); }); __syncthreads();
                    attnA_pass<4, 1>((LAS char*)lds, prow, ssqa, P0, wave, lane, pf, [&]() { a_first_issue<1>(pf, prow, P0, wave, lane); }); __syncthreads();
                    const int u2 = unit_of(it + 1); const bool nextA = (u2 >= U_B && u2 < U_B + U_A);
                    const int v2 = u2 - U_B; const bf16_t* prow2 = PROJ + (size_t)(v2 / 128) * SEQ * NP + ((v2 >> 3) & 15) * 64; const int P02 = (v2 & 7) * 256;
                    attnA_pass<1, 2>((LAS char*)lds, prow, ssqa, P0, wave, lane, pf, [&]() { if (nextA) a_first_issue<16>(pf, prow2, P02, wave, lane); });
                    __syncthreads();
                    if (!nextA) break;
                    ++it;
                }
            } } else { if (ATT_MASK & 4) {
                const int v = u - U_B - U_A, b = v / 32, hd = (v >> 3) & 3, qb = v & 7; const size_t rq = (size_t)b * SEQ + qb * 256, rm = (size_t)b * NMEM;
                attn_dense_unit<128, 128, 128, 1>((LAS char*)lds, PROJ + rq * NP + C_MQ + hd * 128, NP, MKV + rm * 1024 + hd * 128, 1024, MKV, 1024,
                                               MKV + rm * 1024 + 512 + hd * 128, 1024, NMEM, PROJ + rq * NP + C_MG + hd * 128, NP, SSQY + rq * 32 + 24 + hd);
            } }
        }
    }
    SEAM(3);

    if (IN(4)) for (int rep = 0; rep < REPS(4); ++rep) { if (rep) grid.sync();
        pg8::Gemm g{PROJ + C_AG, WOUT, NP, 2048, 2048}; pg8::StaticOrder S; S.init(T, DM, G, bx);
        LAS f32x4* rtab = (LAS f32x4*)(lds + pg8::STAGE_BYTES);
        for (int i = 0; i < 2; ++i) { Unit u;
            if (S.next(i, u) && tid < 256) {
                const float* sp = SSQY + ((size_t)u.pm * 256 + tid) * 32;
                float sa = 0.f, sb = 0.f, sm = 0.f;
#pragma unroll
                for (int j = 0; j < 4; ++j) { const f32x4 t4 = *(const f32x4*)(sp + 4 * j); sa += (t4[0] + t4[1]) + (t4[2] + t4[3]); }
#pragma unroll
                for (int j = 4; j < 6; ++j) { const f32x4 t4 = *(const f32x4*)(sp + 4 * j); sb += (t4[0] + t4[1]) + (t4[2] + t4[3]); }
                { const f32x4 t4 = *(const f32x4*)(sp + 24); sm = (t4[0] + t4[1]) + (t4[2] + t4[3]); }
                const float ra = __builtin_amdgcn_rsqf(sa * (1.0f / 1024.0f) + EPS), rb = __builtin_amdgcn_rsqf(sb * (1.0f / 512.0f) + EPS), rm = __builtin_amdgcn_rsqf(sm * (1.0f / 512.0f) + EPS);
                rtab[i * 256 + tid] = (f32x4){ra / rb, rb / rm, rm, 0.f};
            } }
        __syncthreads();
        EpiOut E{PROJ + C_AQ, H, PSTAT, rtab};
        pg8::gemm_phase<EpiOut, true>(lds, g, S, E);
    }
    SEAM(4);

    if (IN(5)) {
        f32x4 gg[4], bb[4];
#pragma unroll
        for (int j = 0; j < 4; ++j) { gg[j] = *((const f32x4*)a.g_post + lane + 64 * j); bb[j] = *((const f32x4*)a.b_post + lane + 64 * j); }
        u32x2 npk[4]; f32x2 np = {0.f, 0.f};
        if (gw < T) {
            if (lane < 16) np = *(const f32x2*)(PSTAT + ((size_t)gw * 16 + lane) * 2);
#pragma unroll
            for (int j = 0; j < 4; ++j) npk[j] = *((const u32x2*)(PROJ + (size_t)gw * NP + C_AQ) + lane + 64 * j);
        }
        for (int m = gw; m < T; m += NGW) {
            float s = np[0], q = np[1];
            u32x2 pk[4];
#pragma unroll
            for (int j = 0; j < 4; ++j) pk[j] = npk[j];
            if (m + NGW < T) {
                np = (f32x2){0.f, 0.f};
                if (lane < 16) np = *(const f32x2*)(PSTAT + ((size_t)(m + NGW) * 16 + lane) * 2);
#pragma unroll
                for (int j = 0; j < 4; ++j) npk[j] = *((const u32x2*)(PROJ + (size_t)(m + NGW) * NP + C_AQ) + lane + 64 * j);
            }
            s = wave_sum(s); q = wave_sum(q);
            const float mean = s * (1.f / DM), var = fmaxf(q * (1.f / DM) - mean * mean, 0.f), rstd = 1.0f / sqrtf(var + EPS);
            f32x4* orow = (f32x4*)(a.out + (size_t)m * DM) + lane;
#pragma unroll
            for (int j = 0; j < 4; ++j) {
                const f32x4 v = {__builtin_bit_cast(float, pk[j].x << 16), __builtin_bit_cast(float, pk[j].x & 0xffff0000u), __builtin_bit_cast(float, pk[j].y << 16), __builtin_bit_cast(float, pk[j].y & 0xffff0000u)};
                orow[64 * j] = (v - mean) * rstd * gg[j] + bb[j];
            }
        }
    }
#undef IN
#undef SEAM
}

extern "C" void kernel_launch(void* const* d_in, const int* in_sizes, int n_in, void* d_out, int out_size, void* d_ws, size_t ws_size, hipStream_t stream) {
    static int grid_blocks = 0;
    if (grid_blocks == 0) {
        int dev = 0, cus = 0, per_cu = 0;
        hipGetDevice(&dev);
        hipDeviceGetAttribute(&cus, hipDeviceAttributeMultiprocessorCount, dev);
        hipFuncSetAttribute((const void*)fwd_mega, hipFuncAttributeMaxDynamicSharedMemorySize, LDS_BYTES);
        hipOccupancyMaxActiveBlocksPerMultiprocessor(&per_cu, (const void*)fwd_mega, NTHREADS, LDS_BYTES);
        if (per_cu < 1) { fprintf(stderr, "kernel_launch: occupancy query reports %d blocks/CU\n", per_cu); per_cu = 1; }
        if (per_cu > 1) per_cu = 1;
        grid_blocks = cus * per_cu;
        if (ws_size < WS_END) { fprintf(stderr, "kernel_launch: workspace too small (%zu < %zu)\n", ws_size, (size_t)WS_END); }
    }
    (void)hipMemsetAsync((unsigned char*)d_ws + WS_BAR, 0, XCD_BAR_WORDS * 4, stream);
    Args a{};
    a.x = (const float*)d_in[0]; a.mem = (const float*)d_in[1]; a.pos = (const int*)d_in[2]; a.g_emb = (const float*)d_in[3]; a.b_emb = (const float*)d_in[4];
    a.w_in = (const float*)d_in[5]; a.g_cq = (const float*)d_in[6]; a.g_ckv = (const float*)d_in[7]; a.w_uq = (const float*)d_in[8]; a.w_ukv = (const float*)d_in[9];
    a.w_mem_kv = (const float*)d_in[10]; a.g_out_a = (const float*)d_in[11]; a.g_out_b = (const float*)d_in[12]; a.g_out_m = (const float*)d_in[13]; a.w_out = (const float*)d_in[14];
    a.g_post = (const float*)d_in[15]; a.b_post = (const float*)d_in[16]; a.out = (float*)d_out; a.ws = (unsigned char*)d_ws; a.ph_lo = 0; a.ph_hi = 6;
    void* args[] = {&a};
    hipError_t e = hipLaunchCooperativeKernel((const void*)fwd_mega, dim3(grid_blocks), dim3(NTHREADS), args, LDS_BYTES, stream);
    if (e != hipSuccess) fprintf(stderr, "cooperative launch failed: %s (grid %d)\n", hipGetErrorString(e), grid_blocks);
}
```

Before: 1.305 ms.

## Store attention Q/K/V and MLA KV head-major; split phase-2 GEMMs across block groups

The projection epilogue now writes the A-group Q, K and V into separate head-major buffers of shape (batch*head, seq, 64). The MLA rotary key goes to its own compact buffer, and the MLA KV output is also laid out head-major. This makes the sliding-window and latent attention loads contiguous instead of striding through a 6144-wide row, and the remaining projection columns shrink to a 3072-wide buffer. Phase 2 also gives a quarter of the blocks the memory K/V GEMM plus the tail of the KV GEMM, while the rest take the Q up-projection, so the three GEMMs run concurrently rather than back to back. The epilogues gain more index arithmetic, and the post-output buffers are reused under a new stride.

```diff
diff --git a/kernel.hip b/kernel.hip
--- a/kernel.hip
+++ b/kernel.hip
@@ -17,17 +17,18 @@
 typedef __bf16 bf16x2_t __attribute__((ext_vector_type(2)));
 
 constexpr int BATCH = 16, SEQ = 2048, DM = 1024, T = BATCH * SEQ, NMEM = 256;
-constexpr int NP = 6144;
-constexpr int C_AQ = 0, C_AK = 1024, C_AV = 2048, C_AG = 3072, C_BG = 4096, C_MG = 4608, C_MQ = 5120, C_CQ = 5632, C_CKV = 5888, C_KR = 6016;
+constexpr int N1 = 6144;
+constexpr int NP = 3072, WOFF = 3072;
+constexpr int C_AG = 0, C_BG = 1024, C_MG = 1536, C_MQ = 2048, C_CQ = 2560, C_CKV = 2816, C_KR = 2944;
 constexpr float EPS = 1e-5f;
 constexpr float LOG2E = 1.4426950408889634f;
 constexpr float ALPHA = 1.189207115002721f;
 constexpr float NEGBIG = -1e30f;
 
 constexpr size_t MiB = 1u << 20;
-constexpr size_t WS_PROJ = 0, WS_KVB = 384 * MiB, WS_WIN = 448 * MiB, WS_WOUT = 460 * MiB, WS_WMEM = 464 * MiB, WS_WUQ = 466 * MiB, WS_WUKV = 467 * MiB,
+constexpr size_t WS_PROJ = 0, WS_QH = 192 * MiB  , WS_KVB = 384 * MiB, WS_WIN = 448 * MiB, WS_WOUT = 460 * MiB, WS_WMEM = 464 * MiB, WS_WUQ = 466 * MiB, WS_WUKV = 467 * MiB,
                  WS_MEMB = 468 * MiB, WS_MKV = 476 * MiB, WS_ROPEA = 484 * MiB, WS_ROPEB = 486 * MiB, WS_XSTAT = 490 * MiB, WS_SSQQ = 491 * MiB, WS_SSQKV = 492 * MiB,
-                 WS_SSQY = 493 * MiB, WS_PSTAT = 497 * MiB, WS_BAR = 501 * MiB, WS_END = 502 * MiB;
+                 WS_SSQY = 493 * MiB, WS_PSTAT = 497 * MiB, WS_BAR = 501 * MiB, WS_KR = 502 * MiB  , WS_END = 504 * MiB;
 constexpr size_t OUT_H = 0, OUT_QB = 64 * MiB;
 
 constexpr int LDS_BYTES = 155648;
@@ -53,10 +54,11 @@
 struct Gemm { const bf16_t* A; const bf16_t* Bt; int lda, ldb, K; };
 
 struct StaticOrder {
-    int nM, nN, nwg, G, c;
-    __device__ void init(int M, int N, int G_, int c_) { nM = M / BM; nN = N / BM; nwg = nM * nN; G = G_; c = c_; }
+    int nM, nN, nwg, G, c, base, limit;
+    __device__ void init(int M, int N, int G_, int c_) { nM = M / BM; nN = N / BM; nwg = nM * nN; G = G_; c = c_; base = 0; limit = nwg; }
+    __device__ void window(int base_, int limit_) { base = base_; limit = limit_; }
     __device__ bool next(int i, Unit& u) const {
-        const long L = (long)i * G + c; if (L >= nwg) return false;
+        const long L = (long)base + (long)i * G + c; if (c < 0 || L >= limit) return false;
         int wgid = (int)L; { const int q = nwg / NXCD, r = nwg % NXCD, xcd = wgid % NXCD, off = wgid / NXCD; wgid = (xcd < r ? xcd * (q + 1) : r * (q + 1) + (xcd - r) * q) + off; }
         const int nig = WGM * nN, gid = wgid / nig, fm = gid * WGM, gsz = (nM - fm) < WGM ? (nM - fm) : WGM;
         u.pm = fm + ((wgid % nig) % gsz); u.pn = (wgid % nig) / gsz; return true;
@@ -169,7 +171,7 @@
 }
 
 struct EpiProj {
-    bf16_t* O; const float* ropeA; const float* ropeB; float* ssqq; float* ssqkv;
+    bf16_t* O; bf16_t* QH; bf16_t* KR; const float* ropeA; const float* ropeB; float* ssqq; float* ssqkv;
     DI void hook(f32x4 (&)[2][2][4][2], int, int, int, int) const {}
     DI void operator()(const f32x4 (&acc)[2][2][4][2], const Unit& u, int ui, int wr, int wc, int fr, int fq) const {
         const int row0 = u.pm * 256 + wr * 64 + fr, col0 = u.pn * 256 + wc * 32 + 8 * fq;
@@ -192,7 +194,11 @@
                     if (bj == 0) s0 = q; else s1 = q;
                     if (rA) rope4(v0, v1, ca0, ca1);
                     if (rB && bj == 1) rope4(v0, v1, cb0, cb1);
-                    store8(O + (size_t)row * NP + col0 + bj * 128, v0, v1);
+                    if (u.pn < 12) {
+                        const int head = (u.pn & 3) * 4 + bj * 2 + (wc >> 1), dim = (wc & 1) * 32 + 8 * fq, bb = row / SEQ, ss = row - bb * SEQ;
+                        store8(QH + (size_t)(u.pn >> 2) * ((size_t)T * 1024) + ((size_t)(bb * 16 + head) * SEQ + ss) * 64 + dim, v0, v1);
+                    } else if (rB && bj == 1) store8(KR + (size_t)row * 32 + 8 * fq, v0, v1);
+                    else store8(O + (size_t)row * NP + (col0 - WOFF) + bj * 128, v0, v1);
                 }
                 if (sq) {
                     float s = (u.pn == 22) ? (s0 + s1) : s0;
@@ -237,8 +243,9 @@
                 const int row = row0 + ai * 128 + m * 16;
                 const f32x4 sq = *(const f32x4*)(ssqkv + (size_t)row * 4);
                 const float rs = __builtin_amdgcn_rsqf(((sq[0] + sq[1]) + (sq[2] + sq[3])) * (1.0f / 128.0f) + EPS);
-#pragma unroll
-                for (int bj = 0; bj < 2; ++bj) store8(O + (size_t)row * 1024 + col0 + bj * 128, acc[ai][bj][m][0] * rs, acc[ai][bj][m][1] * rs);
+                const int bb = row / SEQ, ss = row - bb * SEQ;
+#pragma unroll
+                for (int bj = 0; bj < 2; ++bj) store8(O + ((size_t)(bb * 8 + 2 * u.pn + bj) * SEQ + ss) * 128 + wc * 32 + 8 * fq, acc[ai][bj][m][0] * rs, acc[ai][bj][m][1] * rs);
                 asm volatile("" ::: "memory");
             }
     }
@@ -287,7 +294,7 @@
                     const f32x4 h0 = {__builtin_bit_cast(float, hw.x << 16), __builtin_bit_cast(float, hw.x & 0xffff0000u), __builtin_bit_cast(float, hw.y << 16), __builtin_bit_cast(float, hw.y & 0xffff0000u)};
                     const f32x4 h1 = {__builtin_bit_cast(float, hw.z << 16), __builtin_bit_cast(float, hw.z & 0xffff0000u), __builtin_bit_cast(float, hw.w << 16), __builtin_bit_cast(float, hw.w & 0xffff0000u)};
                     const f32x4 v0 = acc[ai][bj][m][0] * rsm + h0 * ALPHA, v1 = acc[ai][bj][m][1] * rsm + h1 * ALPHA;
-                    store8(stage + (size_t)row * NP + col0 + bj * 128, v0, v1);
+                    store8(stage + (size_t)row * DM + col0 + bj * 128, v0, v1);
                     s += ((v0[0] + v0[1]) + (v0[2] + v0[3])) + ((v1[0] + v1[1]) + (v1[2] + v1[3]));
                     q += ((v0[0] * v0[0] + v0[1] * v0[1]) + (v0[2] * v0[2] + v0[3] * v0[3])) + ((v1[0] * v1[0] + v1[1] * v1[1]) + (v1[2] * v1[2] + v1[3] * v1[3]));
                 }
@@ -450,6 +457,7 @@
 constexpr int A_OSTP = 64;
 DI int a_swz(int row, int chunk) { return ((chunk ^ row ^ (row >> 4)) & 15) * 4; }
 constexpr int A_ML_OFF = 256 * A_OSTP * 4, A_VW_OFF = A_ML_OFF + 2048, A_VP = 144, A_VWB = 2 * 32 * A_VP;
+struct AHead { const bf16_t* q; const bf16_t* k; const bf16_t* v; bf16_t* gate; };
 struct APf { u32x4 kc[4], vc[4]; bf16x8 qf[4]; };
 template <int DIL> DI void a_geom(int P0, int w, int r32, int& qpos, int& kb0) {
     if (DIL == 16) { const int cls = w + 8 * (r32 >> 4); qpos = P0 + cls + 16 * (r32 & 15); kb0 = 0; }
@@ -458,22 +466,22 @@
 }
 template <int DIL> DI int a_kbase(int w, int kb0, int i) { if (DIL == 16) return (w + 8 * (i >> 2)) + 512 * (i & 3); else return kb0 + DIL * 32 * i; }
 DI int a_clamp(int p) { return p < 0 ? 0 : (p > SEQ - 1 ? SEQ - 1 : p); }
-template <int DIL> DI void a_issue_kv(APf& pf, const bf16_t* prow, int kb, int lane) {
+template <int DIL> DI void a_issue_kv(APf& pf, const AHead& hp, int kb, int lane) {
     const int kbs = __builtin_amdgcn_readfirstlane(((unsigned)kb < (unsigned)SEQ) ? kb : 0);
-    const char* sb = (const char*)(prow + (size_t)kbs * NP);
-#pragma unroll
-    for (int j = 0; j < 4; ++j) { const int c = lane + 64 * j, r = c >> 3, ch = c & 7; const unsigned vo = (unsigned)(DIL * r * NP + 8 * ch) * 2u;
-        pf.kc[j] = *(const u32x4*)(sb + vo + C_AK * 2); pf.vc[j] = *(const u32x4*)(sb + vo + C_AV * 2); }
-}
-template <int DIL> DI void a_first_issue(APf& pf, const bf16_t* prow, int P0, int w, int lane) {
+    const char* sbk = (const char*)(hp.k + (size_t)kbs * 64); const char* sbv = (const char*)(hp.v + (size_t)kbs * 64);
+#pragma unroll
+    for (int j = 0; j < 4; ++j) { const int c = lane + 64 * j, r = c >> 3, ch = c & 7; const unsigned vo = (unsigned)(DIL * r * 64 + 8 * ch) * 2u;
+        pf.kc[j] = *(const u32x4*)(sbk + vo); pf.vc[j] = *(const u32x4*)(sbv + vo); }
+}
+template <int DIL> DI void a_first_issue(APf& pf, const AHead& hp, int P0, int w, int lane) {
     const int r32 = lane & 31, h = lane >> 5; int qpos, kb0; a_geom<DIL>(P0, w, r32, qpos, kb0);
-    const bf16_t* qr = prow + (size_t)qpos * NP + C_AQ + 8 * h;
+    const bf16_t* qr = hp.q + (size_t)qpos * 64 + 8 * h;
 #pragma unroll
     for (int s = 0; s < 4; ++s) pf.qf[s] = *(const bf16x8*)(qr + 16 * s);
-    a_issue_kv<DIL>(pf, prow, a_kbase<DIL>(w, kb0, 0), lane);
+    a_issue_kv<DIL>(pf, hp, a_kbase<DIL>(w, kb0, 0), lane);
 }
 template <int DIL, int PASS, class NextFn>
-DI void attnA_pass(LAS char* lds, const bf16_t* prow  , float* ssq  , int P0, int w, int lane_, APf& pf, NextFn next_issue) {
+DI void attnA_pass(LAS char* lds, const AHead& hp, float* ssq  , int P0, int w, int lane_, APf& pf, NextFn next_issue) {
     int lane = lane_; asm volatile("" : "+v"(lane));
     const int r32 = lane & 31, h = lane >> 5;
     int qpos, kb0; constexpr int NSUB = (DIL == 16) ? 8 : 5;
@@ -496,7 +504,7 @@
     }
     auto kbase_of = [&](int i) -> int { return a_kbase<DIL>(w, kb0, i); };
     LAS char* kw = vw; LAS char* vw2 = vw + 32 * A_VP;
-    auto issue = [&](int i) { a_issue_kv<DIL>(pf, prow, kbase_of(i), lane); };
+    auto issue = [&](int i) { a_issue_kv<DIL>(pf, hp, kbase_of(i), lane); };
     auto vstore = [&]() {
 #pragma unroll
         for (int j = 0; j < 4; ++j) { const int c = lane + 64 * j, r = c >> 3, ch = c & 7; *(LAS u32x4*)(kw + r * A_VP + ch * 16) = pf.kc[j]; *(LAS u32x4*)(vw2 + r * A_VP + ch * 16) = pf.vc[j]; }
@@ -506,7 +514,7 @@
     const int voff = (4 * h + tq) * A_VP + (16 * blk + 4 * tp) * 2;
     const int koff = r32 * A_VP + 16 * h;
     APf pb2;
-    a_issue_kv<DIL>(pb2, prow, kbase_of(1), lane);
+    a_issue_kv<DIL>(pb2, hp, kbase_of(1), lane);
     auto vstoreB = [&]() {
 #pragma unroll
         for (int j = 0; j < 4; ++j) { const int c = lane + 64 * j, r = c >> 3, ch = c & 7; *(LAS u32x4*)(kw + r * A_VP + ch * 16) = pb2.kc[j]; *(LAS u32x4*)(vw2 + r * A_VP + ch * 16) = pb2.vc[j]; }
@@ -568,7 +576,7 @@
     compute(0);
 #pragma unroll 1
     for (int i = 1; i < NSUB; i += 2) {
-        vstoreB(); if (i + 2 < NSUB) a_issue_kv<DIL>(pb2, prow, kbase_of(i + 2), lane); compute(i);
+        vstoreB(); if (i + 2 < NSUB) a_issue_kv<DIL>(pb2, hp, kbase_of(i + 2), lane); compute(i);
         if (i + 1 < NSUB) { vstore(); if (i + 3 < NSUB) issue(i + 3); compute(i + 1); }
     }
     next_issue();
@@ -582,7 +590,7 @@
     } else {
         const float ltot = lrun + __shfl_xor(lrun, 32), inv = 1.0f / ltot;
         const int q0pos = qpos - r32;
-        epi_rows<64>((LAS float*)vw, o, inv, (bf16_t*)prow + (size_t)q0pos * NP + C_AG, NP, ssq + (size_t)q0pos * 32, lane);
+        epi_rows<64>((LAS float*)vw, o, inv, hp.gate + (size_t)q0pos * NP, NP, ssq + (size_t)q0pos * 32, lane);
     }
 }
 
@@ -590,12 +598,12 @@
     scale = 1.0f;
     if (n < 2048) { const int d = n & 63, base = n - d; if (n < 1024) scale = 0.125f * LOG2E; return base + (d < 16 ? ((d & 7) * 2 + (d >> 3)) : d); }
     if (n < 4096) return n;
-    if (n < 4352) return C_CQ + (n - 4096);
-    if (n < 4480) return C_CKV + (n - 4352);
-    if (n < 4512) { const int d = n - 4480; return C_KR + ((d & 15) * 2 + (d >> 4)); }
-    if (n < 5024) return C_BG + (n - 4512);
-    if (n < 5536) { scale = 0.08838834764831845f * LOG2E; return C_MQ + (n - 5024); }
-    return C_MG + (n - 5536);
+    if (n < 4352) return WOFF + C_CQ + (n - 4096);
+    if (n < 4480) return WOFF + C_CKV + (n - 4352);
+    if (n < 4512) { const int d = n - 4480; return WOFF + C_KR + ((d & 15) * 2 + (d >> 4)); }
+    if (n < 5024) return WOFF + C_BG + (n - 4512);
+    if (n < 5536) { scale = 0.08838834764831845f * LOG2E; return WOFF + C_MQ + (n - 5024); }
+    return WOFF + C_MG + (n - 5536);
 }
 template <int MODE>
 DI void tr_item(const float* W, int K, int N, bf16_t* WT, const float* g0, const float* g1, const float* g2, LAS float* scr, int item, int lane) {
@@ -706,7 +714,7 @@
     const int G = gridDim.x, bx = blockIdx.x;
     const int gw = bx * 8 + wave, NGW = G * 8;
     unsigned char* ws = a.ws;
-    bf16_t* PROJ = (bf16_t*)(ws + WS_PROJ); bf16_t* KVB = (bf16_t*)(ws + WS_KVB); bf16_t* WIN = (bf16_t*)(ws + WS_WIN); bf16_t* WOUT = (bf16_t*)(ws + WS_WOUT);
+    bf16_t* PROJ = (bf16_t*)(ws + WS_PROJ); bf16_t* QHB = (bf16_t*)(ws + WS_QH); bf16_t* KRB = (bf16_t*)(ws + WS_KR); bf16_t* KVB = (bf16_t*)(ws + WS_KVB); bf16_t* WIN = (bf16_t*)(ws + WS_WIN); bf16_t* WOUT = (bf16_t*)(ws + WS_WOUT);
     bf16_t* WMEM = (bf16_t*)(ws + WS_WMEM); bf16_t* WUQ = (bf16_t*)(ws + WS_WUQ); bf16_t* WUKV = (bf16_t*)(ws + WS_WUKV); bf16_t* MEMB = (bf16_t*)(ws + WS_MEMB);
     bf16_t* MKV = (bf16_t*)(ws + WS_MKV); float* ROPEA = (float*)(ws + WS_ROPEA); float* ROPEB = (float*)(ws + WS_ROPEB); float* XSTAT = (float*)(ws + WS_XSTAT);
     float* SSQQ = (float*)(ws + WS_SSQQ); float* SSQKV = (float*)(ws + WS_SSQKV); float* SSQY = (float*)(ws + WS_SSQY); float* PSTAT = (float*)(ws + WS_PSTAT);
@@ -790,8 +798,8 @@
 #endif
 
     if (IN(1)) for (int rep = 0; rep < REPS(1); ++rep) { if (rep) grid.sync();
-        pg8::Gemm g{H, WIN, DM, DM, DM}; pg8::StaticOrder S; S.init(T, NP, G, bx);
-        EpiProj E{PROJ, ROPEA, ROPEB, SSQQ, SSQKV};
+        pg8::Gemm g{H, WIN, DM, DM, DM}; pg8::StaticOrder S; S.init(T, N1, G, bx);
+        EpiProj E{PROJ, QHB, KRB, ROPEA, ROPEB, SSQQ, SSQKV};
         pg8::gemm_phase<EpiProj, false>(lds, g, S, E);
     }
     SEAM(1);
@@ -800,9 +808,12 @@
 #ifndef P2_MASK
 #define P2_MASK 7
 #endif
-        if (P2_MASK & 1) { pg8::Gemm g{PROJ + C_CQ, WUQ, NP, 256, 256}; pg8::StaticOrder S; S.init(T, 768, G, bx); EpiQ E{QB, ROPEB, SSQQ}; pg8::gemm_phase<EpiQ, false>(lds, g, S, E); }
-        if (P2_MASK & 2) { pg8::Gemm g{PROJ + C_CKV, WUKV, NP, 128, 128}; pg8::StaticOrder S; S.init(T, 1024, G, bx); EpiKV E{KVB, SSQKV}; pg8::gemm_phase<EpiKV, false>(lds, g, S, E); }
-        if (P2_MASK & 4) { pg8::Gemm g{MEMB, WMEM, DM, DM, DM}; pg8::StaticOrder S; S.init(BATCH * NMEM, 1024, G, (bx + 64) % G); EpiPlain E{MKV, 1024}; pg8::gemm_phase<EpiPlain, false>(lds, g, S, E); }
+        const int G3 = (G * 3) / 4, Gm = G - G3; const bool tail = (bx >= G3);
+        if (P2_MASK & 1) { pg8::Gemm g{PROJ + C_CQ, WUQ, NP, 256, 256}; pg8::StaticOrder S; S.init(T, 768, G3, tail ? -1 : bx); EpiQ E{QB, ROPEB, SSQQ}; pg8::gemm_phase<EpiQ, false>(lds, g, S, E); }
+        if (P2_MASK & 2) { pg8::Gemm g{PROJ + C_CKV, WUKV, NP, 128, 128}; pg8::StaticOrder S; S.init(T, 1024, tail ? Gm : G3, tail ? bx - G3 : bx);
+            const int nkv = (T / 256) * 4; if (tail) S.window(nkv - Gm, nkv); else S.window(0, nkv - Gm);
+            EpiKV E{KVB, SSQKV}; pg8::gemm_phase<EpiKV, false>(lds, g, S, E); }
+        if (P2_MASK & 4) { pg8::Gemm g{MEMB, WMEM, DM, DM, DM}; pg8::StaticOrder S; S.init(BATCH * NMEM, 1024, Gm, tail ? bx - G3 : -1); EpiPlain E{MKV, 1024}; pg8::gemm_phase<EpiPlain, false>(lds, g, S, E); }
     }
     SEAM(2);
 
@@ -820,21 +831,24 @@
 #endif
             if (u < U_B) { if (ATT_MASK & 1) {
                 const int b = u / 32, hd = (u >> 2) & 7, qb = u & 3; const size_t r0 = (size_t)b * SEQ, rq = r0 + qb * 512;
-                attn_dense_unit<96, 64, 64, 2>((LAS char*)lds, QB + rq * 768 + hd * 96, 768, KVB + r0 * 1024 + hd * 128, 1024, PROJ + r0 * NP + C_KR, NP,
-                                            KVB + r0 * 1024 + hd * 128 + 64, 1024, SEQ, PROJ + rq * NP + C_BG + hd * 64, NP, SSQY + rq * 32 + 16 + hd);
+                const size_t hb = ((size_t)(b * 8 + hd) * SEQ) * 128;
+                attn_dense_unit<96, 64, 64, 2>((LAS char*)lds, QB + rq * 768 + hd * 96, 768, KVB + hb, 128, KRB + r0 * 32, 32,
+                                            KVB + hb + 64, 128, SEQ, PROJ + rq * NP + C_BG + hd * 64, NP, SSQY + rq * 32 + 16 + hd);
             } } else if (u < U_B + U_A) { if (ATT_MASK & 2) {
                 APf pf;
-                { const int v = u - U_B; a_first_issue<16>(pf, PROJ + (size_t)(v / 128) * SEQ * NP + ((v >> 3) & 15) * 64, (v & 7) * 256, wave, lane); }
+                auto mk_head = [&](int v_) -> AHead { const int b_ = v_ / 128, hd_ = (v_ >> 3) & 15; const size_t hb = ((size_t)(b_ * 16 + hd_) * SEQ) * 64, tq = (size_t)T * 1024;
+                    return AHead{QHB + hb, QHB + tq + hb, QHB + 2 * tq + hb, PROJ + (size_t)b_ * SEQ * NP + C_AG + hd_ * 64}; };
+                { const int v = u - U_B; const AHead h0 = mk_head(v); a_first_issue<16>(pf, h0, (v & 7) * 256, wave, lane); }
                 for (;;) {
                     const int ucur = unit_of(it);
                     const int v = ucur - U_B, b = v / 128, hd = (v >> 3) & 15, blk = v & 7; const int P0 = blk * 256;
-                    const bf16_t* prow = PROJ + (size_t)b * SEQ * NP + hd * 64;
+                    const AHead hp = mk_head(v);
                     float* ssqa = SSQY + (size_t)b * SEQ * 32 + hd;
-                    attnA_pass<16, 0>((LAS char*)lds, prow, ssqa, P0, wave, lane, pf, [&]() { a_first_issue<4>(pf, prow, P0, wave, lane); }); __syncthreads();
-                    attnA_pass<4, 1>((LAS char*)lds, prow, ssqa, P0, wave, lane, pf, [&]() { a_first_issue<1>(pf, prow, P0, wave, lane); }); __syncthreads();
+                    attnA_pass<16, 0>((LAS char*)lds, hp, ssqa, P0, wave, lane, pf, [&]() { a_first_issue<4>(pf, hp, P0, wave, lane); }); __syncthreads();
+                    attnA_pass<4, 1>((LAS char*)lds, hp, ssqa, P0, wave, lane, pf, [&]() { a_first_issue<1>(pf, hp, P0, wave, lane); }); __syncthreads();
                     const int u2 = unit_of(it + 1); const bool nextA = (u2 >= U_B && u2 < U_B + U_A);
-                    const int v2 = u2 - U_B; const bf16_t* prow2 = PROJ + (size_t)(v2 / 128) * SEQ * NP + ((v2 >> 3) & 15) * 64; const int P02 = (v2 & 7) * 256;
-                    attnA_pass<1, 2>((LAS char*)lds, prow, ssqa, P0, wave, lane, pf, [&]() { if (nextA) a_first_issue<16>(pf, prow2, P02, wave, lane); });
+                    const int v2 = nextA ? u2 - U_B : v; const AHead hp2 = mk_head(v2); const int P02 = (v2 & 7) * 256;
+                    attnA_pass<1, 2>((LAS char*)lds, hp, ssqa, P0, wave, lane, pf, [&]() { if (nextA) a_first_issue<16>(pf, hp2, P02, wave, lane); });
                     __syncthreads();
                     if (!nextA) break;
                     ++it;
@@ -864,7 +878,7 @@
                 rtab[i * 256 + tid] = (f32x4){ra / rb, rb / rm, rm, 0.f};
             } }
         __syncthreads();
-        EpiOut E{PROJ + C_AQ, H, PSTAT, rtab};
+        EpiOut E{QHB, H, PSTAT, rtab};
         pg8::gemm_phase<EpiOut, true>(lds, g, S, E);
     }
     SEAM(4);
@@ -877,7 +891,7 @@
         if (gw < T) {
             if (lane < 16) np = *(const f32x2*)(PSTAT + ((size_t)gw * 16 + lane) * 2);
 #pragma unroll
-            for (int j = 0; j < 4; ++j) npk[j] = *((const u32x2*)(PROJ + (size_t)gw * NP + C_AQ) + lane + 64 * j);
+            for (int j = 0; j < 4; ++j) npk[j] = *((const u32x2*)(QHB + (size_t)gw * DM) + lane + 64 * j);
         }
         for (int m = gw; m < T; m += NGW) {
             float s = np[0], q = np[1];
@@ -888,7 +902,7 @@
                 np = (f32x2){0.f, 0.f};
                 if (lane < 16) np = *(const f32x2*)(PSTAT + ((size_t)(m + NGW) * 16 + lane) * 2);
 #pragma unroll
-                for (int j = 0; j < 4; ++j) npk[j] = *((const u32x2*)(PROJ + (size_t)(m + NGW) * NP + C_AQ) + lane + 64 * j);
+                for (int j = 0; j < 4; ++j) npk[j] = *((const u32x2*)(QHB + (size_t)(m + NGW) * DM) + lane + 64 * j);
             }
             s = wave_sum(s); q = wave_sum(q);
             const float mean = s * (1.f / DM), var = fmaxf(q * (1.f / DM) - mean * mean, 0.f), rstd = 1.0f / sqrtf(var + EPS);
```

Result: faster. 1.265 ms (-3.0%).
